# Kernel optimization log

Measured on AMD Instinct MI355X. Metric: run time of the kernel, lower is better.

The kernel has to match this reference:

```python
"""One inference step of a hybrid decoder layer stack (Hymba-style parallel head groups).

Each layer: RMSNorm -> single combined input projection whose columns are partitioned
between two parallel head groups reading the same normalised input:
  A) Griffin RG-LRU recurrent group (12 heads x 128): gelu gate branch * RG-LRU(conv4(x_a))
  B) short gated convolution group (8 channel groups x 128): B * conv3(C * v)
Each group output gets a per-head RMSNorm; the outputs are concatenated and sent through
ONE output projection, added to the residual. Then RMSNorm -> gated MLP whose gate branch
passes a causal depthwise width-3 convolution before GeLU (ConvFFN), residual add.
A final RMSNorm closes the trunk. 16 learned meta tokens are prepended to prompt sequences.

Inputs:
  x_prompt        (BATCH, SEQ, D_MODEL)
  x_sample        (DEC_BATCH, DEC_SEQ, D_MODEL)
  state_lru_h     (DEPTH, DEC_BATCH, D_A)              RG-LRU hidden state
  state_lru_conv  (DEPTH, DEC_BATCH, CONV_A-1, D_A)    last 3 pre-conv rows of RG-LRU branch
  state_sconv     (DEPTH, DEC_BATCH, CONV_B-1, D_B)    last 2 rows of C*v (short-conv input)
  state_ffn_conv  (DEPTH, DEC_BATCH, CONV_F-1, D_FF)   last 2 up-projected gate rows of ConvFFN
  meta_tokens     (N_META, D_MODEL)
  per-layer weights stacked on a leading DEPTH axis, g_final (D_MODEL,)

Output tuple:
  y_prompt            (BATCH, SEQ, D_MODEL)
  y_sample            (DEC_BATCH, DEC_SEQ, D_MODEL)
  new_p_lru_h         (DEPTH, BATCH, D_A)
  new_p_lru_conv      (DEPTH, BATCH, CONV_A-1, D_A)
  new_p_sconv         (DEPTH, BATCH, CONV_B-1, D_B)
  new_p_ffn_conv      (DEPTH, BATCH, CONV_F-1, D_FF)
  new_s_lru_h         (DEPTH, DEC_BATCH, D_A)
  new_s_lru_conv      (DEPTH, DEC_BATCH, CONV_A-1, D_A)
  new_s_sconv         (DEPTH, DEC_BATCH, CONV_B-1, D_B)
  new_s_ffn_conv      (DEPTH, DEC_BATCH, CONV_F-1, D_FF)
"""
import jax, jax.numpy as jnp
from jax import lax

D_MODEL = 2048
BATCH = 4
SEQ = 2048
DEPTH = 1
DEC_BATCH = 128
DEC_SEQ = 8

N_META = 16
D_A = 1536
LRU_BLOCK = 128
N_LRU_BLOCKS = D_A // LRU_BLOCK
CONV_A = 4
LRU_C = 8.0
D_B = 1024
N_SC_GROUPS = 8
CONV_B = 3
D_MIX = D_A + D_B
D_IN = 2 * D_A + 3 * D_B
D_FF = 3 * D_MODEL
CONV_F = 3
EPS = 1e-6


def rmsnorm(x, g):
    xf = x.astype(jnp.float32)
    ms = jnp.mean(xf * xf, axis=-1, keepdims=True)
    return (xf * lax.rsqrt(ms + EPS) * g.astype(jnp.float32)).astype(x.dtype)


def group_rmsnorm(y, g, n_groups):
    shp = y.shape
    yf = y.astype(jnp.float32).reshape(shp[:-1] + (n_groups, shp[-1] // n_groups))
    ms = jnp.mean(yf * yf, axis=-1, keepdims=True)
    yn = (yf * lax.rsqrt(ms + EPS)).reshape(shp)
    return (yn * g.astype(jnp.float32)).astype(y.dtype)


def causal_dwconv(x, buf, w):
    width = w.shape[0]
    t_len = x.shape[1]
    xp = jnp.concatenate([buf.astype(x.dtype), x], axis=1)
    w = w.astype(x.dtype)
    y = xp[:, 0:t_len] * w[0]
    for k in range(1, width):
        y = y + xp[:, k:k + t_len] * w[k]
    return y, xp[:, t_len:]


def rg_lru(x, h0, w_gate_a, b_gate_a, w_gate_x, b_gate_x, lam):
    bsz, t_len, _ = x.shape
    xf = x.astype(jnp.float32)
    xb = xf.reshape(bsz, t_len, N_LRU_BLOCKS, LRU_BLOCK)
    r = jax.nn.sigmoid(jnp.einsum("btnk,nkj->btnj", xb, w_gate_a.astype(jnp.float32)).reshape(bsz, t_len, D_A)
                       + b_gate_a.astype(jnp.float32))
    i = jax.nn.sigmoid(jnp.einsum("btnk,nkj->btnj", xb, w_gate_x.astype(jnp.float32)).reshape(bsz, t_len, D_A)
                       + b_gate_x.astype(jnp.float32))
    log_a = -LRU_C * r * jax.nn.softplus(-lam.astype(jnp.float32))
    a = jnp.exp(log_a)
    u = jnp.sqrt(-jnp.expm1(2.0 * log_a)) * (i * xf)

    def step(h, au):
        a_t, u_t = au
        h = a_t * h + u_t
        return h, h

    h_last, hs = lax.scan(step, h0.astype(jnp.float32),
                          (jnp.swapaxes(a, 0, 1), jnp.swapaxes(u, 0, 1)))
    return jnp.swapaxes(hs, 0, 1), h_last


def hybrid_layer(x, st_h, st_rconv, st_sconv, st_fconv,
                 g_mix, w_in, conv_a_w, conv_a_b, w_gate_a, b_gate_a, w_gate_x, b_gate_x,
                 lru_lambda, conv_b_w, g_out_a, g_out_b, w_o, g_ffn, w_up, conv_f_w,
                 conv_f_b, w_down):
    xn = rmsnorm(x, g_mix)
    z = jnp.einsum("btd,de->bte", xn, w_in)
    xa, ga, gb, gc, vb = jnp.split(z, [D_A, 2 * D_A, 2 * D_A + D_B, 2 * D_A + 2 * D_B], axis=-1)
    xa_c, new_rconv = causal_dwconv(xa, st_rconv, conv_a_w)
    xa_c = xa_c + conv_a_b
    hs, new_h = rg_lru(xa_c, st_h, w_gate_a, b_gate_a, w_gate_x, b_gate_x, lru_lambda)
    y_a = jax.nn.gelu(ga) * hs.astype(x.dtype)
    u = gc * vb
    uc, new_sconv = causal_dwconv(u, st_sconv, conv_b_w)
    y_b = gb * uc
    y_mix = jnp.concatenate([group_rmsnorm(y_a, g_out_a, N_LRU_BLOCKS),
                             group_rmsnorm(y_b, g_out_b, N_SC_GROUPS)], axis=-1)
    x = x + jnp.einsum("bte,ed->btd", y_mix, w_o)
    xn2 = rmsnorm(x, g_ffn)
    up = jnp.einsum("btd,df->btf", xn2, w_up)
    gate, val = jnp.split(up, [D_FF], axis=-1)
    gate_c, new_fconv = causal_dwconv(gate, st_fconv, conv_f_w)
    hid = jax.nn.gelu(gate_c + conv_f_b) * val
    x = x + jnp.einsum("btf,fd->btd", hid, w_down)
    return x, new_h, new_rconv, new_sconv, new_fconv


def setup_inputs(seed: int = 0) -> dict:
    key = jax.random.key(seed)
    ks = jax.random.split(key, 32)
    f32 = jnp.float32
    L = DEPTH

    def nrm(k, shape, scale):
        return jax.random.normal(k, shape, f32) * scale

    a0 = jax.random.uniform(ks[15], (L, D_A), f32, 0.9, 0.999)
    return {
        "x_prompt": nrm(ks[0], (BATCH, SEQ, D_MODEL), 1.0),
        "x_sample": nrm(ks[1], (DEC_BATCH, DEC_SEQ, D_MODEL), 1.0),
        "state_lru_h": nrm(ks[2], (L, DEC_BATCH, D_A), 0.5),
        "state_lru_conv": nrm(ks[3], (L, DEC_BATCH, CONV_A - 1, D_A), 1.0),
        "state_sconv": nrm(ks[4], (L, DEC_BATCH, CONV_B - 1, D_B), 1.0),
        "state_ffn_conv": nrm(ks[5], (L, DEC_BATCH, CONV_F - 1, D_FF), 1.0),
        "meta_tokens": nrm(ks[6], (N_META, D_MODEL), 1.0),
        "g_mix": 1.0 + nrm(ks[7], (L, D_MODEL), 0.02),
        "w_in": nrm(ks[8], (L, D_MODEL, D_IN), D_MODEL ** -0.5),
        "conv_a_w": nrm(ks[9], (L, CONV_A, D_A), CONV_A ** -0.5),
        "conv_a_b": nrm(ks[10], (L, D_A), 0.02),
        "w_gate_a": nrm(ks[11], (L, N_LRU_BLOCKS, LRU_BLOCK, LRU_BLOCK), LRU_BLOCK ** -0.5),
        "b_gate_a": nrm(ks[12], (L, D_A), 0.02),
        "w_gate_x": nrm(ks[13], (L, N_LRU_BLOCKS, LRU_BLOCK, LRU_BLOCK), LRU_BLOCK ** -0.5),
        "b_gate_x": nrm(ks[14], (L, D_A), 0.02),
        "lru_lambda": jnp.log(a0) - jnp.log1p(-a0),
        "conv_b_w": nrm(ks[16], (L, CONV_B, D_B), CONV_B ** -0.5),
        "g_out_a": 1.0 + nrm(ks[17], (L, D_A), 0.02),
        "g_out_b": 1.0 + nrm(ks[18], (L, D_B), 0.02),
        "w_o": nrm(ks[19], (L, D_MIX, D_MODEL), D_MIX ** -0.5),
        "g_ffn": 1.0 + nrm(ks[20], (L, D_MODEL), 0.02),
        "w_up": nrm(ks[21], (L, D_MODEL, 2 * D_FF), D_MODEL ** -0.5),
        "conv_f_w": nrm(ks[22], (L, CONV_F, D_FF), CONV_F ** -0.5),
        "conv_f_b": nrm(ks[23], (L, D_FF), 0.02),
        "w_down": nrm(ks[24], (L, D_FF, D_MODEL), D_FF ** -0.5),
        "g_final": 1.0 + nrm(ks[25], (D_MODEL,), 0.02),
    }


def reference(x_prompt, x_sample, state_lru_h, state_lru_conv, state_sconv, state_ffn_conv,
              meta_tokens, g_mix, w_in, conv_a_w, conv_a_b, w_gate_a, b_gate_a, w_gate_x,
              b_gate_x, lru_lambda, conv_b_w, g_out_a, g_out_b, w_o, g_ffn, w_up, conv_f_w,
              conv_f_b, w_down, g_final):
    dt = x_prompt.dtype
    meta = jnp.broadcast_to(meta_tokens.astype(dt)[None], (BATCH, N_META, D_MODEL))
    xp = jnp.concatenate([meta, x_prompt], axis=1)
    xs = x_sample
    zero_h = jnp.zeros((BATCH, D_A), jnp.float32)
    zero_rconv = jnp.zeros((BATCH, CONV_A - 1, D_A), dt)
    zero_sconv = jnp.zeros((BATCH, CONV_B - 1, D_B), dt)
    zero_fconv = jnp.zeros((BATCH, CONV_F - 1, D_FF), dt)

    p_h, p_rc, p_sc, p_fc = [], [], [], []
    s_h, s_rc, s_sc, s_fc = [], [], [], []
    for l in range(DEPTH):
        lw = (g_mix[l], w_in[l], conv_a_w[l], conv_a_b[l], w_gate_a[l], b_gate_a[l],
              w_gate_x[l], b_gate_x[l], lru_lambda[l], conv_b_w[l], g_out_a[l], g_out_b[l],
              w_o[l], g_ffn[l], w_up[l], conv_f_w[l], conv_f_b[l], w_down[l])
        xp, h1, rc1, sc1, fc1 = hybrid_layer(xp, zero_h, zero_rconv, zero_sconv, zero_fconv, *lw)
        xs, h2, rc2, sc2, fc2 = hybrid_layer(xs, state_lru_h[l], state_lru_conv[l],
                                             state_sconv[l], state_ffn_conv[l], *lw)
        p_h.append(h1); p_rc.append(rc1); p_sc.append(sc1); p_fc.append(fc1)
        s_h.append(h2); s_rc.append(rc2); s_sc.append(sc2); s_fc.append(fc2)

    y_prompt = rmsnorm(xp, g_final)[:, N_META:]
    y_sample = rmsnorm(xs, g_final)
    return (y_prompt, y_sample,
            jnp.stack(p_h), jnp.stack(p_rc), jnp.stack(p_sc), jnp.stack(p_fc),
            jnp.stack(s_h), jnp.stack(s_rc), jnp.stack(s_sc), jnp.stack(s_fc))
```

## Files before the change

### kernel.hip

```cpp
#include <hip/hip_runtime.h>
#include <cstdio>

#ifndef REP_MASK
#define REP_MASK 0x00
#endif
#ifndef MK_N_LAUNCHES
#define MK_N_LAUNCHES 1
#endif

#define LAS __attribute__((address_space(3)))
#define CAS __attribute__((address_space(4)))
typedef unsigned short bf16_t;
typedef short bf16x8 __attribute__((ext_vector_type(8)));
typedef float f32x4 __attribute__((ext_vector_type(4)));
typedef unsigned u32x4 __attribute__((ext_vector_type(4)));
typedef unsigned u32x2 __attribute__((ext_vector_type(2)));

constexpr int D = 2048, NMETA = 16, SEQ = 2048, TP = SEQ + NMETA, NB = 4, MPR = NB * TP;
constexpr int NS = 128, TS = 8, MSR = NS * TS, M = MPR + MSR;
constexpr int MP = 9472;
constexpr int DA = 1536, DB = 1024, DIN = 6144, DMIX = 2560, DFF = 6144, NH = 12;
constexpr float EPS = 1e-6f;
constexpr int NCH = 33;
constexpr size_t O_YP = 0, O_YS = O_YP + (size_t)NB * SEQ * D, O_PH = O_YS + (size_t)MSR * D, O_PRC = O_PH + NB * DA,
                 O_PSC = O_PRC + NB * 3 * DA, O_PFC = O_PSC + NB * 2 * DB, O_SH = O_PFC + NB * 2 * DFF, O_SRC = O_SH + NS * DA,
                 O_SSC = O_SRC + (size_t)NS * 3 * DA, O_SFC = O_SSC + (size_t)NS * 2 * DB, O_END = O_SFC + (size_t)NS * 2 * DFF;
constexpr size_t MiB = 1u << 20;
constexpr int CW_TK6 = 4096, CTL_WORDS = 4096 + 256 * 64;
constexpr int P6_SPLIT = 6, P4_SPLIT = 4, CW_TK4 = CW_TK6 + 64 * 64;
constexpr int GRID = 256;
constexpr size_t WS_WIN = 1 * MiB;
constexpr size_t WS_WO = WS_WIN + (size_t)DIN * D * 2;
constexpr size_t WS_WUP = WS_WO + (size_t)D * DMIX * 2;
constexpr size_t WS_WDN = WS_WUP + (size_t)2 * DFF * D * 2;
constexpr size_t WS_WG = WS_WDN + (size_t)D * DFF * 2;
constexpr size_t WS_XB = WS_WG + (size_t)2 * NH * 128 * 128 * 2;
constexpr size_t XB_ROWS = 9600;
constexpr size_t WS_Z = WS_XB + XB_ROWS * D * 2;
constexpr size_t WS_YM = WS_Z + (size_t)MP * DIN * 2;
constexpr size_t WS_RS1 = WS_YM + (size_t)MP * DMIX * 2;
constexpr size_t WS_SSQ = WS_RS1 + (size_t)MP * 4;
constexpr size_t WS_TOT = WS_SSQ + (size_t)MP * 32 * 4;
constexpr size_t WS_LA = WS_TOT + (size_t)NB * NCH * DA * 2 * 4;
constexpr size_t WS_UU = WS_LA + (size_t)MPR * DA * 2;
constexpr size_t WS_END = WS_UU + (size_t)MPR * DA * 2;

struct Params;
typedef const CAS Params& PRef;
struct Params {
    const float *x_prompt, *x_sample, *st_h, *st_rc, *st_sc, *st_fc, *meta, *g_mix, *w_in, *conv_a_w, *conv_a_b, *w_gate_a, *b_gate_a,
        *w_gate_x, *b_gate_x, *lam, *conv_b_w, *g_out_a, *g_out_b, *w_o, *g_ffn, *w_up, *conv_f_w, *conv_f_b, *w_down, *g_final;
    float* out; unsigned char* ws; int ph_lo, ph_hi;
};

__device__ __forceinline__ unsigned cvt_pk_bf16(float lo, float hi) { unsigned r; asm volatile("v_cvt_pk_bf16_f32 %0, %1, %2" : "=v"(r) : "v"(lo), "v"(hi)); return r; }
__device__ __forceinline__ float bf_lo(unsigned w) { return __builtin_bit_cast(float, w << 16); }
__device__ __forceinline__ float bf_hi(unsigned w) { return __builtin_bit_cast(float, w & 0xffff0000u); }
__device__ __forceinline__ void unpack8(const u32x4 w, float (&f)[8]) { f[0] = bf_lo(w.x); f[1] = bf_hi(w.x); f[2] = bf_lo(w.y); f[3] = bf_hi(w.y); f[4] = bf_lo(w.z); f[5] = bf_hi(w.z); f[6] = bf_lo(w.w); f[7] = bf_hi(w.w); }
__device__ __forceinline__ u32x4 pack8(const float (&f)[8]) { u32x4 w; w.x = cvt_pk_bf16(f[0], f[1]); w.y = cvt_pk_bf16(f[2], f[3]); w.z = cvt_pk_bf16(f[4], f[5]); w.w = cvt_pk_bf16(f[6], f[7]); return w; }
__device__ __forceinline__ float wave_sum(float v) {
#pragma unroll
    for (int o = 1; o < 64; o <<= 1) v += __shfl_xor(v, o);
    return v;
}
__device__ __forceinline__ float sum16(float v) {
    v += __shfl_xor(v, 1); v += __shfl_xor(v, 2); v += __shfl_xor(v, 4); v += __shfl_xor(v, 8); return v;
}
__device__ __forceinline__ float sigmoidf_(float x) { return __builtin_amdgcn_rcpf(1.0f + __expf(-x)); }
__device__ __forceinline__ float gelu_tanh(float x) {
    constexpr float K1 = -2.0f * 0.7978845608028654f * 1.4426950408889634f, K2 = K1 * 0.044715f;
    const float t = x * __builtin_fmaf(x * x, K2, K1);
    return x * __builtin_amdgcn_rcpf(1.0f + __builtin_amdgcn_exp2f(t));
}
__device__ __forceinline__ int opaque_tid() { int t = threadIdx.x; asm volatile("" : "+v"(t)); return t; }
typedef float f32x2 __attribute__((ext_vector_type(2)));
__device__ __forceinline__ f32x2 gelu_mul2(f32x2 g, f32x2 v) {
    constexpr float K1 = -2.0f * 0.7978845608028654f * 1.4426950408889634f, K2 = K1 * 0.044715f;
    const f32x2 t = g * ((g * g) * K2 + K1);
    f32x2 e; e.x = __builtin_amdgcn_exp2f(t.x); e.y = __builtin_amdgcn_exp2f(t.y);
    const f32x2 d = e + 1.0f;
    f32x2 r; r.x = __builtin_amdgcn_rcpf(d.x); r.y = __builtin_amdgcn_rcpf(d.y);
    return (g * v) * r;
}
template <int CTRL> __device__ __forceinline__ float dppf(float old, float src) {
    return __builtin_bit_cast(float, __builtin_amdgcn_update_dpp(__builtin_bit_cast(int, old), __builtin_bit_cast(int, src), CTRL, 0xF, 0xF, false));
}
__device__ __forceinline__ void row_decode(int r, int& is_s, int& seq, int& t) {
    if (r < MPR) { seq = (r >= TP) + (r >= 2 * TP) + (r >= 3 * TP); t = r - seq * TP; is_s = 0; }
    else { const int q = r - MPR; seq = q >> 3; t = q & 7; is_s = 1; }
}
__device__ __forceinline__ const float* x_row_ptr(const float* xp, const float* xs, const float* meta, int r) {
    int is_s, seq, t; row_decode(r, is_s, seq, t);
    if (is_s) return xs + (size_t)(r - MPR) * D;
    return t < NMETA ? meta + (size_t)t * D : xp + ((size_t)seq * SEQ + (t - NMETA)) * D;
}
__device__ __forceinline__ float* y_row_ptr(float* out, int r) {
    if (r >= M) return nullptr;
    int is_s, seq, t; row_decode(r, is_s, seq, t);
    if (is_s) return out + O_YS + (size_t)(r - MPR) * D;
    return t < NMETA ? nullptr : out + O_YP + ((size_t)seq * SEQ + (t - NMETA)) * D;
}

namespace pg8 {
constexpr int BM = 256, BK = 64, HALF = 128, HTB = HALF * BK * 2, STAGE_BYTES = 8 * HTB, NXCD = 8, WGM = 2;
__host__ __device__ __forceinline__ int lds_byte(int r, int c) { const int st = (r >> 4) * 2 + (c >> 5), rr = r & 15, cc = c & 31, ob = rr * 64 + cc * 2; return st * 1024 + (ob ^ (((ob >> 9) & 1) << 5)); }
__host__ __device__ __forceinline__ void stage_rc(int b, int& R, int& C) { const int st = b / 1024, sb = b % 1024, swz = sb ^ (((sb >> 9) & 1) << 5); R = (st >> 1) * 16 + swz / 64; C = (st & 1) * 32 + (swz % 64) / 2; }
struct Unit { int pm, pn, kb, nk, piece, lu, idx; };
struct Gemm { const bf16_t* A; const bf16_t* Bt; int nM, nN, K; size_t a_tstep, a_hstep; };
struct StaticOrder {
    int nM, nN, nwg, G, c, nt, split, nfull, nleft, limit = 1 << 20, first = 0;
    __device__ __forceinline__ void init(int nM_, int nN_, int G_, int c_, int nt_, int split_) { nM = nM_; nN = nN_; nwg = nM * nN; G = G_; c = c_; nt = nt_; nfull = (nwg / G) * G; nleft = nwg - nfull;
        split = (split_ > 1 && nleft > 0 && nleft * split_ <= G && (nt / split_) * split_ == nt && ((nt / split_) & 1) == 0) ? split_ : 1; }
    __device__ __forceinline__ void map(int L, Unit& u) const {
        int wgid = L; { const int q = nwg / NXCD, r = nwg % NXCD, xcd = wgid % NXCD, off = wgid / NXCD; wgid = (xcd < r ? xcd * (q + 1) : r * (q + 1) + (xcd - r) * q) + off; }
        const int nig = WGM * nN, gid = wgid / nig, rem = wgid - gid * nig, fm = gid * WGM, glast = nM % WGM;
        if (nM - fm >= WGM || glast == 0) { u.pm = fm + (rem & (WGM - 1)); u.pn = rem / WGM; }
        else { u.pm = fm + rem % glast; u.pn = rem / glast; }
    }
    __device__ __forceinline__ bool next(int i, Unit& u) const {
        u.kb = 0; u.nk = nt; u.piece = -1; u.lu = 0; u.idx = i;
        i += first; if (i >= limit) return false;
        const long L = (long)i * G + c;
        if (L < nfull || split == 1) { if (L >= nwg) return false; map((int)L, u); return true; }
        if (L >= nfull + G || c >= nleft * split) return false;
        u.lu = c % nleft; u.piece = c / nleft; u.nk = nt / split; u.kb = u.piece * u.nk; map(nfull + u.lu, u); return true;
    }
};

constexpr int SLAB_SLOTS = 6;
template <int P, int A, int Mi>
__device__ __forceinline__ void reduce_rowgroup(f32x4 (&acc)[2][2][4][2], const unsigned char* slab0, int tid, int nsl) {
    const unsigned char* sp = slab0 + (size_t)((A * 4 + Mi) * SLAB_SLOTS) * 16384 + tid * 16;
#pragma unroll
    for (int b = 0; b < 2; ++b) {
        f32x4 s0 = (f32x4){0.f, 0.f, 0.f, 0.f}, s1 = s0;
#pragma unroll
        for (int src = 0; src < SLAB_SLOTS; ++src) {
            if (src == P) { s0 += acc[A][b][Mi][0]; s1 += acc[A][b][Mi][1]; }
            else if (src < 4 || src < nsl) { float f[8]; unpack8(*(const u32x4*)(sp + (size_t)src * 16384 + b * 8192), f); s0 += (f32x4){f[0], f[1], f[2], f[3]}; s1 += (f32x4){f[4], f[5], f[6], f[7]}; }
        }
        acc[A][b][Mi][0] = s0; acc[A][b][Mi][1] = s1;
    }
}
template <class Epi, bool FFNMAP, bool ALIGN_EPI, bool SP2>
__device__ __forceinline__ void gemm_phase(LAS unsigned char* lds, const Gemm g, const StaticOrder& S, const Epi& E, float* slabs, unsigned* tickets, bool dry = false) {
    int tid = threadIdx.x; asm volatile("" : "+v"(tid));
    const int wid = __builtin_amdgcn_readfirstlane(tid >> 6), lane = tid & 63, wr = wid >> 2, wc = wid & 3, fr = lane & 15, fq = lane >> 4;
    const int K = g.K;
    unsigned voffA[2], voffB[2];
#pragma unroll
    for (int i = 0; i < 2; ++i) { int R, C; stage_rc(tid * 16 + i * 8192, R, C); const int Ra = FFNMAP ? (126 * (R >> 6) + 4 * (R & 15) + ((R >> 4) & 3)) : R;
        voffA[i] = (unsigned)(Ra * K + C) * 2u; voffB[i] = (unsigned)(R * K + C) * 2u; }
    const size_t kstep = (size_t)(BK * 2);
    const size_t hstepA = g.a_hstep, tstepA = g.a_tstep;
    const size_t hstepB = (size_t)HALF * K * 2, tstepB = 2 * hstepB;
    const unsigned ldsw = (unsigned)wid * 1024u;
    const int aoff = lds_byte(wr * 64 + fr, fq * 8), boff = lds_byte(wc * 32 + fr, fq * 8);
#define PG8_SA(b, h) (((b) * 2 + (h)) * HTB)
#define PG8_SB(b, h) ((4 + (b) * 2 + (h)) * HTB)
#define PG8_STAGE(bufoff, gbase, voff) do { _Pragma("unroll") for (int _i = 0; _i < 2; ++_i) \
        __builtin_amdgcn_global_load_lds((const unsigned*)((const char*)(gbase) + (voff)[_i]), (LAS unsigned*)(lds + (bufoff) + ldsw + _i * 8192), 16, 0, 0); } while (0)
#define PG8_LDA(dst, b, h) do { _Pragma("unroll") for (int m = 0; m < 4; ++m) _Pragma("unroll") for (int k = 0; k < 2; ++k) dst[m][k] = *(const LAS bf16x8*)(lds + PG8_SA(b, h) + aoff + m * 2048 + k * 1024); } while (0)
#define PG8_LDB(dst, b, h) do { _Pragma("unroll") for (int n = 0; n < 2; ++n) _Pragma("unroll") for (int k = 0; k < 2; ++k) dst[n][k] = *(const LAS bf16x8*)(lds + PG8_SB(b, h) + boff + n * 2048 + k * 1024); } while (0)
#define PG8_MMA(ai, bj, At, Bt) do { __builtin_amdgcn_s_setprio(1); _Pragma("unroll") for (int m = 0; m < 4; ++m) _Pragma("unroll") for (int n = 0; n < 2; ++n) _Pragma("unroll") for (int k = 0; k < 2; ++k) \
        acc[ai][bj][m][n] = __builtin_amdgcn_mfma_f32_16x16x32_bf16(Bt[n][k], At[m][k], acc[ai][bj][m][n], 0, 0, 0); __builtin_amdgcn_s_setprio(0); } while (0)
#define PG8_WAIT_V(n) asm volatile("s_waitcnt vmcnt(" #n ")" ::: "memory")
#define PG8_WAIT_L(n) asm volatile("s_waitcnt lgkmcnt(" #n ")" ::: "memory")
#define PG8_BAR __builtin_amdgcn_s_barrier()
#define PG8_SCHED __builtin_amdgcn_sched_barrier(0)
    Unit cur, nxt; int ui = 0;
    if (!S.next(0, cur)) return;
    f32x4 acc[2][2][4][2];
#pragma unroll
    for (int a = 0; a < 2; ++a)
#pragma unroll
        for (int b = 0; b < 2; ++b)
#pragma unroll
            for (int m = 0; m < 4; ++m)
#pragma unroll
                for (int n = 0; n < 2; ++n) acc[a][b][m][n] = (f32x4){0.f, 0.f, 0.f, 0.f};
    bf16x8 At[4][2], B0[2][2], B1[2][2];
    const char* cA = (const char*)g.A + (size_t)cur.pm * tstepA + (size_t)cur.kb * kstep; const char* cB = (const char*)g.Bt + (size_t)cur.pn * tstepB + (size_t)cur.kb * kstep;
    if constexpr (SP2) {
        PG8_STAGE(PG8_SB(0, 0), cB, voffB); PG8_STAGE(PG8_SB(0, 1), cB + hstepB, voffB); PG8_STAGE(PG8_SA(0, 0), cA, voffA); PG8_STAGE(PG8_SA(0, 1), cA + hstepA, voffA);
        if (wr == 1) PG8_BAR;
        PG8_WAIT_V(2); PG8_BAR;
        PG8_STAGE(PG8_SB(1, 0), cB + kstep, voffB); PG8_STAGE(PG8_SA(1, 0), cA + kstep, voffA); PG8_STAGE(PG8_SB(1, 1), cB + hstepB + kstep, voffB);
        PG8_WAIT_V(6); PG8_BAR;
    } else {
        PG8_STAGE(PG8_SB(0, 0), cB, voffB); PG8_STAGE(PG8_SA(0, 0), cA, voffA); PG8_STAGE(PG8_SB(0, 1), cB + hstepB, voffB); PG8_STAGE(PG8_SA(0, 1), cA + hstepA, voffA);
        if (wr == 1) PG8_BAR;
        PG8_WAIT_V(4); PG8_BAR;
        PG8_STAGE(PG8_SB(1, 0), cB + kstep, voffB); PG8_STAGE(PG8_SA(1, 0), cA + kstep, voffA); PG8_STAGE(PG8_SB(1, 1), cB + hstepB + kstep, voffB);
        PG8_WAIT_V(6); PG8_BAR;
    }
    for (;;) {
        const bool has_next = S.next(ui + 1, nxt);
        const char* nA = has_next ? (const char*)g.A + (size_t)nxt.pm * tstepA + (size_t)nxt.kb * kstep : cA; const char* nB = has_next ? (const char*)g.Bt + (size_t)nxt.pn * tstepB + (size_t)nxt.kb * kstep : cB;
        const int nt = cur.nk;
        for (int t = 0; t < nt; t += 2) {
            const bool last = (t == nt - 2);
            const char* a1 = cA + (size_t)(t + 1) * kstep;
            const char* a2 = last ? nA : cA + (size_t)(t + 2) * kstep; const char* b2 = last ? nB : cB + (size_t)(t + 2) * kstep;
            const char* a3 = a2 + kstep; const char* b3 = b2 + kstep;
            if constexpr (SP2) {
            PG8_LDB(B0, 0, 0); PG8_LDB(B1, 0, 1); PG8_SCHED; PG8_LDA(At, 0, 0); PG8_STAGE(PG8_SA(1, 1), a1 + hstepA, voffA);
            PG8_WAIT_V(8); PG8_WAIT_L(0); PG8_BAR; PG8_MMA(0, 0, At, B0); PG8_MMA(0, 1, At, B1); PG8_BAR; PG8_SCHED;
            PG8_LDA(At, 0, 1); PG8_STAGE(PG8_SB(0, 0), b2, voffB); PG8_STAGE(PG8_SB(0, 1), b2 + hstepB, voffB); PG8_STAGE(PG8_SA(0, 0), a2, voffA);
            PG8_WAIT_V(8); PG8_WAIT_L(0); PG8_BAR; PG8_MMA(1, 0, At, B0); PG8_MMA(1, 1, At, B1); PG8_BAR; PG8_SCHED;
            PG8_LDB(B0, 1, 0); PG8_LDB(B1, 1, 1); PG8_SCHED; PG8_LDA(At, 1, 0); PG8_STAGE(PG8_SA(0, 1), a2 + hstepA, voffA);
            PG8_WAIT_V(8); PG8_WAIT_L(0); PG8_BAR; PG8_MMA(0, 0, At, B0); PG8_MMA(0, 1, At, B1); PG8_BAR; PG8_SCHED;
            PG8_LDA(At, 1, 1); PG8_STAGE(PG8_SB(1, 0), b3, voffB); PG8_STAGE(PG8_SB(1, 1), b3 + hstepB, voffB); PG8_STAGE(PG8_SA(1, 0), a3, voffA);
            PG8_WAIT_V(8); PG8_WAIT_L(0); PG8_BAR; PG8_MMA(1, 0, At, B0); PG8_MMA(1, 1, At, B1); PG8_BAR; PG8_SCHED;
            } else {
            PG8_LDB(B0, 0, 0); PG8_SCHED; PG8_LDA(At, 0, 0); PG8_STAGE(PG8_SA(1, 1), a1 + hstepA, voffA);
            PG8_WAIT_L(8); PG8_BAR; PG8_WAIT_L(0); PG8_MMA(0, 0, At, B0); PG8_BAR; PG8_SCHED;
            PG8_LDB(B1, 0, 1); PG8_STAGE(PG8_SB(0, 0), b2, voffB);
            PG8_BAR; PG8_WAIT_L(0); PG8_MMA(0, 1, At, B1); PG8_BAR;
            PG8_LDA(At, 0, 1); PG8_STAGE(PG8_SA(0, 0), a2, voffA);
            PG8_BAR; PG8_WAIT_L(0); PG8_MMA(1, 0, At, B0); PG8_BAR; PG8_SCHED;
            PG8_STAGE(PG8_SB(0, 1), b2 + hstepB, voffB);
            PG8_WAIT_V(6); PG8_BAR; PG8_MMA(1, 1, At, B1); PG8_BAR;
            PG8_LDB(B0, 1, 0); PG8_SCHED; PG8_LDA(At, 1, 0); PG8_STAGE(PG8_SA(0, 1), a2 + hstepA, voffA);
            PG8_WAIT_L(8); PG8_BAR; PG8_WAIT_L(0); PG8_MMA(0, 0, At, B0); PG8_BAR; PG8_SCHED;
            PG8_LDB(B1, 1, 1); PG8_STAGE(PG8_SB(1, 0), b3, voffB);
            PG8_BAR; PG8_WAIT_L(0); PG8_MMA(0, 1, At, B1); PG8_BAR;
            PG8_LDA(At, 1, 1); PG8_STAGE(PG8_SA(1, 0), a3, voffA);
            PG8_BAR; PG8_WAIT_L(0); PG8_MMA(1, 0, At, B0); PG8_BAR; PG8_SCHED;
            PG8_STAGE(PG8_SB(1, 1), b3 + hstepB, voffB);
            PG8_WAIT_V(6); PG8_BAR; PG8_MMA(1, 1, At, B1); PG8_BAR;
            }
        }
        if constexpr (ALIGN_EPI) { if (wr == 0) PG8_BAR; }
        if (cur.piece < 0 && !dry) E(acc, cur, wr, wc, fr, fq);
        if (!has_next) break;
#pragma unroll
        for (int a = 0; a < 2; ++a)
#pragma unroll
            for (int b = 0; b < 2; ++b)
#pragma unroll
                for (int m = 0; m < 4; ++m)
#pragma unroll
                    for (int n = 0; n < 2; ++n) acc[a][b][m][n] = (f32x4){0.f, 0.f, 0.f, 0.f};
        cur = nxt; cA = nA; cB = nB; ++ui;
        if constexpr (ALIGN_EPI) { if (wr == 1) PG8_BAR; }
    }
    PG8_WAIT_V(0);
    if constexpr (!ALIGN_EPI) { if (wr == 0) PG8_BAR; }
    PG8_BAR;
    if constexpr (Epi::SPLIT) {
    if (cur.piece >= 0 && !dry) {
        unsigned char* slab0 = (unsigned char*)slabs + (size_t)cur.lu * (8 * SLAB_SLOTS * 16384);
        {
            const __amdgpu_buffer_rsrc_t rs = __builtin_amdgcn_make_buffer_rsrc((void*)slab0, (short)0, 8 * SLAB_SLOTS * 16384, 0x00020000);
#pragma unroll
            for (int a = 0; a < 2; ++a)
#pragma unroll
                for (int m = 0; m < 4; ++m) {
                    const int gq = a * 4 + m;
                    if ((gq >> 1) != cur.piece) {
#pragma unroll
                        for (int b = 0; b < 2; ++b) { const f32x4 v0 = acc[a][b][m][0], v1 = acc[a][b][m][1];
                            u32x4 w; w.x = cvt_pk_bf16(v0[0], v0[1]); w.y = cvt_pk_bf16(v0[2], v0[3]); w.z = cvt_pk_bf16(v1[0], v1[1]); w.w = cvt_pk_bf16(v1[2], v1[3]);
                            __builtin_amdgcn_raw_buffer_store_b128(w, rs, (gq * SLAB_SLOTS + cur.piece) * 16384 + b * 8192 + tid * 16, 0, 16); }
                    }
                }
        }
        asm volatile("s_waitcnt vmcnt(0)" ::: "memory");
        __syncthreads();
        const int nsl = S.split;
        if (tid == 0) {
            __hip_atomic_fetch_add(tickets + 64 * cur.lu, 1u, __ATOMIC_RELAXED, __HIP_MEMORY_SCOPE_AGENT);
            if (cur.piece < 4) {
                unsigned sp = 0;
                while (__hip_atomic_load(tickets + 64 * cur.lu, __ATOMIC_RELAXED, __HIP_MEMORY_SCOPE_AGENT) < (unsigned)nsl) { __builtin_amdgcn_s_sleep(2); if (++sp > (1u << 20)) break; }
                __builtin_amdgcn_fence(__ATOMIC_ACQUIRE, "agent"); asm volatile("s_waitcnt vmcnt(0)" ::: "memory");
            }
        }
        __syncthreads();
        if (cur.piece < 4) {
            switch (cur.piece) {
                case 0: reduce_rowgroup<0, 0, 0>(acc, slab0, tid, nsl); reduce_rowgroup<0, 0, 1>(acc, slab0, tid, nsl); break;
                case 1: reduce_rowgroup<1, 0, 2>(acc, slab0, tid, nsl); reduce_rowgroup<1, 0, 3>(acc, slab0, tid, nsl); break;
                case 2: reduce_rowgroup<2, 1, 0>(acc, slab0, tid, nsl); reduce_rowgroup<2, 1, 1>(acc, slab0, tid, nsl); break;
                default: reduce_rowgroup<3, 1, 2>(acc, slab0, tid, nsl); reduce_rowgroup<3, 1, 3>(acc, slab0, tid, nsl); break;
            }
            E(acc, cur, wr, wc, fr, fq, 3u << (2 * cur.piece));
        }
    }
    }
#undef PG8_SA
#undef PG8_SB
#undef PG8_STAGE
#undef PG8_LDA
#undef PG8_LDB
#undef PG8_MMA
#undef PG8_WAIT_V
#undef PG8_WAIT_L
#undef PG8_BAR
#undef PG8_SCHED
}
}

typedef f32x4 Acc[2][2][4][2];

struct EpiZ {
    static constexpr bool SPLIT = false;
    const LAS float* rstab; bf16_t* z; float* out;
    __device__ __forceinline__ void operator()(const Acc& acc, const pg8::Unit& u, int wr, int wc, int fr, int fq) const {
        asm volatile("" : "+v"(fr), "+v"(fq));
        const int col0 = u.pn * 256 + wc * 32 + 8 * fq;
#pragma unroll
        for (int ai = 0; ai < 2; ++ai)
#pragma unroll
            for (int m = 0; m < 4; ++m) {
                const int r = u.pm * 256 + ai * 128 + wr * 64 + m * 16 + fr;
                if (r < M) {
                    const float rs = rstab[u.idx * 256 + ai * 128 + wr * 64 + m * 16 + fr];
                    int is_s, seq, t; row_decode(r, is_s, seq, t);
                    float* so = nullptr;
                    if (u.pn < 6) { if (is_s) { if (t >= TS - 3) so = out + O_SRC + ((size_t)seq * 3 + (t - (TS - 3))) * DA; } else { if (t >= TP - 3) so = out + O_PRC + ((size_t)seq * 3 + (t - (TP - 3))) * DA; } }
#pragma unroll
                    for (int bj = 0; bj < 2; ++bj) {
                        const f32x4 v0 = acc[ai][bj][m][0] * rs, v1 = acc[ai][bj][m][1] * rs;
                        u32x4 w; w.x = cvt_pk_bf16(v0[0], v0[1]); w.y = cvt_pk_bf16(v0[2], v0[3]); w.z = cvt_pk_bf16(v1[0], v1[1]); w.w = cvt_pk_bf16(v1[2], v1[3]);
                        *(u32x4*)(z + (size_t)r * DIN + col0 + bj * 128) = w;
                        if (so) { *(f32x4*)(so + col0 + bj * 128) = v0; *(f32x4*)(so + col0 + bj * 128 + 4) = v1; }
                    }
                }
            }
    }
};
__device__ __forceinline__ void rstd1_table(const float* rstd1, LAS float* tab, const pg8::StaticOrder& S) {
    const int tid = opaque_tid(), q = tid & 255;
    pg8::Unit u;
    for (int i = tid >> 8; S.next(i, u); i += 2) { const int r = u.pm * 256 + q; tab[i * 256 + q] = r < M ? rstd1[r] : 0.f; }
}
struct EpiX1 {
    static constexpr bool SPLIT = true;
    bf16_t* xb; float* ssq;
    __device__ __forceinline__ void operator()(const Acc& acc, const pg8::Unit& u, int wr, int wc, int fr, int fq, unsigned gmask = 0xffu) const {
        asm volatile("" : "+v"(fr), "+v"(fq));
        const int col0 = u.pn * 256 + wc * 32 + 8 * fq;
#pragma unroll
        for (int ai = 0; ai < 2; ++ai) {
            if (!((gmask >> (ai * 4)) & 0xfu)) continue;
            u32x4 xv[4][2];
#pragma unroll
            for (int m = 0; m < 4; ++m) {
                const int r = u.pm * 256 + ai * 128 + wr * 64 + m * 16 + fr;
                const bf16_t* xr = xb + (size_t)(r < M ? r : 0) * D + col0;
#pragma unroll
                for (int bj = 0; bj < 2; ++bj) xv[m][bj] = *(const u32x4*)(xr + bj * 128);
            }
#pragma unroll
            for (int m = 0; m < 4; ++m) {
                if (!((gmask >> (ai * 4 + m)) & 1u)) continue;
                const int r = u.pm * 256 + ai * 128 + wr * 64 + m * 16 + fr;
                const bool valid = r < M;
                float ss = 0.f;
#pragma unroll
                for (int bj = 0; bj < 2; ++bj) {
                    float xf[8]; unpack8(xv[m][bj], xf);
                    const f32x4 a0 = acc[ai][bj][m][0], a1 = acc[ai][bj][m][1];
                    const f32x4 v0 = (f32x4){a0[0] + xf[0], a0[1] + xf[1], a0[2] + xf[2], a0[3] + xf[3]}, v1 = (f32x4){a1[0] + xf[4], a1[1] + xf[5], a1[2] + xf[6], a1[3] + xf[7]};
                    ss += (v0[0] * v0[0] + v0[1] * v0[1]) + (v0[2] * v0[2] + v0[3] * v0[3]) + (v1[0] * v1[0] + v1[1] * v1[1]) + (v1[2] * v1[2] + v1[3] * v1[3]);
                    if (valid) { u32x4 w; w.x = cvt_pk_bf16(v0[0], v0[1]); w.y = cvt_pk_bf16(v0[2], v0[3]); w.z = cvt_pk_bf16(v1[0], v1[1]); w.w = cvt_pk_bf16(v1[2], v1[3]);
                        *(u32x4*)(xb + (size_t)r * D + col0 + bj * 128) = w; }
                }
                ss += __shfl_xor(ss, 16); ss += __shfl_xor(ss, 32);
                if (valid && fq == 0) ssq[(size_t)r * 32 + u.pn * 4 + wc] = ss;
            }
        }
    }
};
struct EpiOut {
    static constexpr bool SPLIT = true;
    const bf16_t* x1b; bf16_t* x2b;
    __device__ __forceinline__ void operator()(const Acc& acc, const pg8::Unit& u, int wr, int wc, int fr, int fq, unsigned gmask = 0xffu) const {
        asm volatile("" : "+v"(fr), "+v"(fq));
        const int col0 = u.pn * 256 + wc * 32 + 8 * fq;
#pragma unroll
        for (int ai = 0; ai < 2; ++ai) {
            if (!((gmask >> (ai * 4)) & 0xfu)) continue;
            u32x4 xv[4][2];
#pragma unroll
            for (int m = 0; m < 4; ++m) {
                const int r = u.pm * 256 + ai * 128 + wr * 64 + m * 16 + fr;
                const bf16_t* xr = x1b + (size_t)(r < M ? r : 0) * D + col0;
#pragma unroll
                for (int bj = 0; bj < 2; ++bj) xv[m][bj] = *(const u32x4*)(xr + bj * 128);
            }
#pragma unroll
            for (int m = 0; m < 4; ++m) {
                if (!((gmask >> (ai * 4 + m)) & 1u)) continue;
                const int r = u.pm * 256 + ai * 128 + wr * 64 + m * 16 + fr;
                if (r < M) {
#pragma unroll
                    for (int bj = 0; bj < 2; ++bj) {
                        float xf[8]; unpack8(xv[m][bj], xf);
                        const f32x4 a0 = acc[ai][bj][m][0], a1 = acc[ai][bj][m][1];
                        u32x4 w; w.x = cvt_pk_bf16(a0[0] + xf[0], a0[1] + xf[1]); w.y = cvt_pk_bf16(a0[2] + xf[2], a0[3] + xf[3]); w.z = cvt_pk_bf16(a1[0] + xf[4], a1[1] + xf[5]); w.w = cvt_pk_bf16(a1[2] + xf[6], a1[3] + xf[7]);
                        *(u32x4*)(x2b + (size_t)r * D + col0 + bj * 128) = w;
                    }
                }
            }
        }
    }
};
struct EpiFFN {
    static constexpr bool SPLIT = false;
    const float* st_fc; bf16_t* hid; float* out; const LAS float* rstab; const LAS float* wtab;
    template <bool PLAIN>
    __device__ __forceinline__ void body(Acc& acc, const pg8::Unit& u, int wr, int wc, int fr, int fq, int gbase, int f0,
                                         const f32x4 (&wv)[4][2]) const {
#pragma unroll
        for (int ai = 0; ai < 2; ++ai) {
            f32x4 s3[2], s2[2];
#pragma unroll
            for (int n = 0; n < 2; ++n)
#pragma unroll
                for (int e = 0; e < 4; ++e) {
                    const float o3 = ai == 0 ? 0.f : dppf<0x121>(0.f, acc[0][0][3][n][e]), o2 = ai == 0 ? 0.f : dppf<0x121>(0.f, acc[0][0][2][n][e]);
                    s3[n][e] = dppf<0x111>(o3, acc[ai][0][3][n][e]); s2[n][e] = dppf<0x111>(o2, acc[ai][0][2][n][e]);
                }
#pragma unroll
            for (int m = 0; m < 4; ++m) {
                const int j = 64 * ai + 4 * fr + m, r = gbase + j;
                const f32x4 c0 = acc[ai][0][m][0], c1 = acc[ai][0][m][1];
                f32x4 p1a = m == 0 ? s3[0] : acc[ai][0][m == 0 ? 0 : m - 1][0], p1b = m == 0 ? s3[1] : acc[ai][0][m == 0 ? 0 : m - 1][1];
                f32x4 p2a = m == 0 ? s2[0] : (m == 1 ? s3[0] : acc[ai][0][m < 2 ? 0 : m - 2][0]), p2b = m == 0 ? s2[1] : (m == 1 ? s3[1] : acc[ai][0][m < 2 ? 0 : m - 2][1]);
                bool valid = j >= 2;
                int is_s = 0, seq = 0, t = 2;
                if constexpr (!PLAIN) {
                    valid = valid && (r < M);
                    row_decode(valid ? r : 0, is_s, seq, t);
                    if (valid && t < 2) {
                        f32x4 s0a = (f32x4){0.f, 0.f, 0.f, 0.f}, s0b = s0a, s1a = s0a, s1b = s0a;
                        if (is_s) { const float* sp = st_fc + (size_t)seq * 2 * DFF + f0; s0a = *(const f32x4*)sp; s0b = *(const f32x4*)(sp + 4); s1a = *(const f32x4*)(sp + DFF); s1b = *(const f32x4*)(sp + DFF + 4); }
                        if (t == 0) { p1a = s1a; p1b = s1b; p2a = s0a; p2b = s0b; } else { p2a = s1a; p2b = s1b; }
                    }
                }
                const f32x4 ga = wv[0][0] * p2a + wv[1][0] * p1a + wv[2][0] * c0 + wv[3][0], gb = wv[0][1] * p2b + wv[1][1] * p1b + wv[2][1] * c1 + wv[3][1];
                const f32x4 va = acc[ai][1][m][0], vb = acc[ai][1][m][1];
                if (valid) {
                    u32x4 w;
                    const f32x2 h0 = gelu_mul2((f32x2){ga[0], ga[1]}, (f32x2){va[0], va[1]}), h1 = gelu_mul2((f32x2){ga[2], ga[3]}, (f32x2){va[2], va[3]});
                    const f32x2 h2 = gelu_mul2((f32x2){gb[0], gb[1]}, (f32x2){vb[0], vb[1]}), h3 = gelu_mul2((f32x2){gb[2], gb[3]}, (f32x2){vb[2], vb[3]});
                    w.x = cvt_pk_bf16(h0.x, h0.y); w.y = cvt_pk_bf16(h1.x, h1.y); w.z = cvt_pk_bf16(h2.x, h2.y); w.w = cvt_pk_bf16(h3.x, h3.y);
                    *(u32x4*)(hid + (size_t)r * DFF + f0) = w;
                    if constexpr (!PLAIN) {
                        const int T = is_s ? TS : TP;
                        if (t >= T - 2) { float* so = out + (is_s ? O_SFC : O_PFC) + ((size_t)seq * 2 + (t - (T - 2))) * DFF + f0; *(f32x4*)so = c0; *(f32x4*)(so + 4) = c1; }
                    }
                }
            }
            __builtin_amdgcn_sched_barrier(0);
        }
    }
    __device__ __forceinline__ void operator()(Acc& acc, const pg8::Unit& u, int wr, int wc, int fr, int fq) const {
        asm volatile("" : "+v"(fr), "+v"(fq));
        const int gbase = 252 * u.pm - 2 + 126 * wr;
        const int f0 = 128 * u.pn + 32 * wc + 8 * fq;
        const LAS float* wt = wtab + u.idx * 512 + 32 * wc + 8 * fq;
        f32x4 wv[4][2];
#pragma unroll
        for (int k = 0; k < 4; ++k) { wv[k][0] = *(const LAS f32x4*)(wt + 128 * k); wv[k][1] = *(const LAS f32x4*)(wt + 128 * k + 4); }
        const LAS float* rt = rstab + u.idx * 256 + wr * 128 + 4 * fr;
#pragma unroll
        for (int ai = 0; ai < 2; ++ai) {
            const f32x4 rs4 = *(const LAS f32x4*)(rt + 64 * ai);
#pragma unroll
            for (int m = 0; m < 4; ++m)
#pragma unroll
                for (int bj = 0; bj < 2; ++bj)
#pragma unroll
                    for (int n = 0; n < 2; ++n) acc[ai][bj][m][n] *= rs4[m];
        }
        const int lo = gbase, hi = gbase + 127;
        bool plain = hi < MPR && lo >= 0;
#pragma unroll
        for (int b2 = 0; b2 < NB; ++b2) { const int s0 = b2 * TP; if (lo <= s0 + 1 && hi >= s0) plain = false; if (lo <= s0 + TP - 1 && hi >= s0 + TP - 2) plain = false; }
        if (plain) body<true>(acc, u, wr, wc, fr, fq, gbase, f0, wv); else body<false>(acc, u, wr, wc, fr, fq, gbase, f0, wv);
    }
};
__device__ __forceinline__ void ffn_rstd_table(const float* ssq, const float* cw, const float* cb, LAS float* tab, LAS float* wtab, const pg8::StaticOrder& S) {
    const int tid = opaque_tid(), q = tid >> 1, half = tid & 1;
    pg8::Unit u;
    for (int i = 0; S.next(i, u); ++i) {
        { const int k = tid >> 7, c = tid & 127, f = 128 * u.pn + c; wtab[i * 512 + tid] = k < 3 ? cw[k * DFF + f] : cb[f]; }
        int r = 252 * u.pm - 2 + 126 * (q >> 7) + (q & 127); r = r < 0 ? 0 : (r >= M ? M - 1 : r);
        const float* sp = ssq + (size_t)r * 32 + 16 * half;
        const f32x4 a = *(const f32x4*)sp, b = *(const f32x4*)(sp + 4), c = *(const f32x4*)(sp + 8), d = *(const f32x4*)(sp + 12);
        float sm = (((a[0] + a[1]) + (a[2] + a[3])) + ((b[0] + b[1]) + (b[2] + b[3]))) + (((c[0] + c[1]) + (c[2] + c[3])) + ((d[0] + d[1]) + (d[2] + d[3])));
        sm += __shfl_xor(sm, 1);
        if (half == 0) tab[i * 256 + q] = __builtin_amdgcn_rsqf(sm * (1.0f / D) + EPS);
    }
}

__device__ __forceinline__ int invperm32(int q) { return 16 * ((q >> 2) & 1) + 4 * (q >> 3) + (q & 3); }
__device__ __forceinline__ void p0_transpose_item(const float* W, int K, int N, const float* kscale, bf16_t* WT, int mode, LAS float* scr, int item, int lane) {
    const int nblk = N / 32, kb = item / nblk, nb = item % nblk, k0 = 64 * kb, n0 = 32 * nb;
    float v[32];
    const float* src = W + (size_t)(k0 + (lane >> 5)) * N + n0 + (lane & 31);
#pragma unroll
    for (int i = 0; i < 32; ++i) v[i] = __builtin_nontemporal_load(src + (size_t)(2 * i) * N);
#pragma unroll
    for (int i = 0; i < 32; ++i) scr[(2 * i + (lane >> 5)) * 33 + (lane & 31)] = v[i];
    asm volatile("s_waitcnt lgkmcnt(0)" ::: "memory");
    int rbase = n0;
    if (mode == 1) { const int bj = n0 >= DFF ? 1 : 0, f = n0 - bj * DFF; rbase = 256 * (f >> 7) + 128 * bj + (f & 96); }
    const int c = lane & 7;
    f32x4 ks0 = (f32x4){1.f, 1.f, 1.f, 1.f}, ks1 = ks0;
    if (kscale) { ks0 = *(const f32x4*)(kscale + k0 + 8 * c); ks1 = *(const f32x4*)(kscale + k0 + 8 * c + 4); }
#pragma unroll
    for (int j = 0; j < 4; ++j) { const int n = (lane >> 3) + 8 * j; const LAS float* sp = scr + (8 * c) * 33 + n;
        u32x4 o; o.x = cvt_pk_bf16(sp[0 * 33] * ks0[0], sp[1 * 33] * ks0[1]); o.y = cvt_pk_bf16(sp[2 * 33] * ks0[2], sp[3 * 33] * ks0[3]);
        o.z = cvt_pk_bf16(sp[4 * 33] * ks1[0], sp[5 * 33] * ks1[1]); o.w = cvt_pk_bf16(sp[6 * 33] * ks1[2], sp[7 * 33] * ks1[3]);
        *(u32x4*)(WT + (size_t)(rbase + (mode == 2 ? n : invperm32(n))) * K + k0 + 8 * c) = o; }
    asm volatile("s_waitcnt lgkmcnt(0)" ::: "memory");
}
constexpr int I_IN = (D / 64) * (DIN / 32), I_O = (DMIX / 64) * (D / 32), I_UP = (D / 64) * (2 * DFF / 32), I_DN = (DFF / 64) * (D / 32), I_G = 2 * NH * 8;
constexpr int IT_O = I_IN, IT_UP = IT_O + I_O, IT_DN = IT_UP + I_UP, IT_G = IT_DN + I_DN, IT_END = IT_G + I_G;
__device__ __forceinline__ void convert_items(PRef p, LAS unsigned char* lds, int rank, int nwaves, int lo, int hi) {
    const int tid_ = opaque_tid(), lane = tid_ & 63, wave = tid_ >> 6;
    unsigned char* ws = p.ws;
    LAS float* scr = (LAS float*)(lds + wave * 16384);
    for (int it = lo + rank; it < hi; it += nwaves) {
        int r = it;
        if (r < I_IN) { p0_transpose_item(p.w_in, D, DIN, p.g_mix, (bf16_t*)(ws + WS_WIN), 0, scr, r, lane); continue; } r -= I_IN;
        if (r < I_O) { p0_transpose_item(p.w_o, DMIX, D, nullptr, (bf16_t*)(ws + WS_WO), 0, scr, r, lane); continue; } r -= I_O;
        if (r < I_UP) { p0_transpose_item(p.w_up, D, 2 * DFF, p.g_ffn, (bf16_t*)(ws + WS_WUP), 1, scr, r, lane); continue; } r -= I_UP;
        if (r < I_DN) { p0_transpose_item(p.w_down, DFF, D, nullptr, (bf16_t*)(ws + WS_WDN), 0, scr, r, lane); continue; } r -= I_DN;
        { const int mat = r >> 3, sub = r & 7, gsel = mat / NH, n = mat % NH;
          p0_transpose_item((gsel ? p.w_gate_x : p.w_gate_a) + (size_t)n * 128 * 128, 128, 128, nullptr, (bf16_t*)(ws + WS_WG) + (size_t)mat * 128 * 128, 0, scr, sub, lane); }
    }
}
constexpr int P1_TAIL_WG0 = (888 % 256), P4_TAIL_WG0 = (296 % 256) * P4_SPLIT, IT_S1 = IT_O + 10600, IT_S2 = IT_S1 + 300, IT_S3 = IT_S2 + 2400;
__device__ __forceinline__ void phase0(PRef p, LAS unsigned char* lds, int G) {
    const int tid = opaque_tid(), lane = tid & 63, wave = tid >> 6;
    unsigned char* ws = p.ws;
    const int gw = blockIdx.x * 8 + wave, NGW = G * 8;
    convert_items(p, lds, gw, NGW, 0, IT_O);
    convert_items(p, lds, gw, NGW, IT_G, IT_END);
    { bf16_t* xb = (bf16_t*)(ws + WS_XB) + (size_t)16 * D; float* rstd1 = (float*)(ws + WS_RS1);
      for (int m = gw; m < M; m += NGW) {
          const f32x4* xr = (const f32x4*)x_row_ptr(p.x_prompt, p.x_sample, p.meta, m) + lane;
          f32x4 v[8]; float s = 0.f;
#pragma unroll
          for (int j = 0; j < 8; ++j) { v[j] = __builtin_nontemporal_load(xr + 64 * j); s += (v[j][0] * v[j][0] + v[j][1] * v[j][1]) + (v[j][2] * v[j][2] + v[j][3] * v[j][3]); }
          s = wave_sum(s);
          if (lane == 0) rstd1[m] = __builtin_amdgcn_rsqf(s * (1.0f / D) + EPS);
          u32x2* o = (u32x2*)(xb + (size_t)m * D) + lane;
#pragma unroll
          for (int j = 0; j < 8; ++j) { u32x2 w; w.x = cvt_pk_bf16(v[j][0], v[j][1]); w.y = cvt_pk_bf16(v[j][2], v[j][3]); o[64 * j] = w; }
      } }
}

__device__ __forceinline__ void branch_b(PRef p, int G) {
    const bf16_t* z = (const bf16_t*)(p.ws + WS_Z); bf16_t* ym = (bf16_t*)(p.ws + WS_YM);
    const int total = (M / 4) * 128;
    for (int idx = blockIdx.x * 512 + opaque_tid(); idx < total; idx += G * 512) {
        const int m0 = (idx >> 7) * 4, g = idx & 127, ch = 8 * g;
        int is_s, seq, t0; row_decode(m0, is_s, seq, t0);
        u32x4 rc[6], rv[6], rg[4];
#pragma unroll
        for (int k = 0; k < 6; ++k) {
            const int mm = (t0 - 2 + k >= 0) ? m0 - 2 + k : m0;
            rc[k] = *(const u32x4*)(z + (size_t)mm * DIN + 4096 + ch); rv[k] = *(const u32x4*)(z + (size_t)mm * DIN + 5120 + ch);
        }
#pragma unroll
        for (int k = 0; k < 4; ++k) rg[k] = *(const u32x4*)(z + (size_t)(m0 + k) * DIN + 3072 + ch);
        const f32x4 w0a = *(const f32x4*)(p.conv_b_w + ch), w0b = *(const f32x4*)(p.conv_b_w + ch + 4), w1a = *(const f32x4*)(p.conv_b_w + DB + ch), w1b = *(const f32x4*)(p.conv_b_w + DB + ch + 4),
                    w2a = *(const f32x4*)(p.conv_b_w + 2 * DB + ch), w2b = *(const f32x4*)(p.conv_b_w + 2 * DB + ch + 4), goa = *(const f32x4*)(p.g_out_b + ch), gob = *(const f32x4*)(p.g_out_b + ch + 4);
        float u[6][8];
#pragma unroll
        for (int k = 0; k < 6; ++k) {
            float a[8], b[8]; unpack8(rc[k], a); unpack8(rv[k], b);
#pragma unroll
            for (int e = 0; e < 8; ++e) u[k][e] = a[e] * b[e];
        }
        if (t0 == 0) {
#pragma unroll
            for (int k = 0; k < 2; ++k) {
                f32x4 a = (f32x4){0.f, 0.f, 0.f, 0.f}, b = a;
                if (is_s) { const float* sp = p.st_sc + ((size_t)seq * 2 + k) * DB + ch; a = *(const f32x4*)sp; b = *(const f32x4*)(sp + 4); }
#pragma unroll
                for (int e = 0; e < 4; ++e) { u[k][e] = a[e]; u[k][4 + e] = b[e]; }
            }
        }
        const int T = is_s ? TS : TP;
#pragma unroll
        for (int k = 0; k < 4; ++k) {
            float gb[8]; unpack8(rg[k], gb);
            float y[8]; float ss = 0.f;
#pragma unroll
            for (int e = 0; e < 8; ++e) {
                const float uc = (e < 4 ? w0a[e & 3] : w0b[e & 3]) * u[k][e] + (e < 4 ? w1a[e & 3] : w1b[e & 3]) * u[k + 1][e] + (e < 4 ? w2a[e & 3] : w2b[e & 3]) * u[k + 2][e];
                y[e] = gb[e] * uc; ss += y[e] * y[e];
            }
            ss = sum16(ss);
            const float rn = __builtin_amdgcn_rsqf(ss * (1.0f / 128.0f) + EPS);
#pragma unroll
            for (int e = 0; e < 8; ++e) y[e] = y[e] * rn * (e < 4 ? goa[e & 3] : gob[e & 3]);
            *(u32x4*)(ym + (size_t)(m0 + k) * DMIX + DA + ch) = pack8(y);
            const int t = t0 + k;
            if (t >= T - 2) { float* so = p.out + (is_s ? O_SSC : O_PSC) + ((size_t)seq * 2 + (t - (T - 2))) * DB + ch;
                *(f32x4*)so = (f32x4){u[k + 2][0], u[k + 2][1], u[k + 2][2], u[k + 2][3]}; *(f32x4*)(so + 4) = (f32x4){u[k + 2][4], u[k + 2][5], u[k + 2][6], u[k + 2][7]}; }
        }
    }
}

constexpr int LW_STRIDE = 272, L_WA = 0, L_WX = 128 * LW_STRIDE, L_CT = 2 * 128 * LW_STRIDE, L_LRU_END = L_CT + 9 * 128 * 4;
static_assert(L_LRU_END <= 131072, "mixer LDS");
constexpr int LRU_WG_PER_HEAD = 21, LRU_NSEG = 33, LRU_PITEMS = NB * LRU_NSEG, LRU_SBLK = 2, LRU_SITEMS = MSR / (16 * LRU_SBLK);
constexpr int LRU_IDLE_J0 = (LRU_PITEMS + 7) / 8;
static_assert(LRU_WG_PER_HEAD * 8 >= LRU_PITEMS + LRU_SITEMS, "waves per head");

template <int CTRL, int BANK> __device__ __forceinline__ float dppfb(float old, float src) {
    return __builtin_bit_cast(float, __builtin_amdgcn_update_dpp(__builtin_bit_cast(int, old), __builtin_bit_cast(int, src), CTRL, 0xF, BANK, false));
}
__device__ __forceinline__ float bcast15(float x, int lane) {
    return __builtin_bit_cast(float, __builtin_amdgcn_ds_bpermute(((lane & 48) | 15) << 2, __builtin_bit_cast(int, x)));
}
__device__ __forceinline__ void scan16(float& P, float& S) {
    float Sd, Pd;
    Sd = dppf<0x111>(0.f, S); Pd = dppf<0x111>(1.f, P); S = __builtin_fmaf(P, Sd, S); P *= Pd;
    Sd = dppf<0x112>(0.f, S); Pd = dppf<0x112>(1.f, P); S = __builtin_fmaf(P, Sd, S); P *= Pd;
    Sd = dppf<0x114>(0.f, S); Pd = dppf<0x114>(1.f, P); S = __builtin_fmaf(P, Sd, S); P *= Pd;
    Sd = dppf<0x118>(0.f, S); Pd = dppf<0x118>(1.f, P); S = __builtin_fmaf(P, Sd, S); P *= Pd;
}
__device__ __forceinline__ void scan16x2(float& P1, float& S1, float& P2, float& S2) {
    asm volatile(
        "s_nop 1\n\t"
        "v_fmac_f32_dpp %1, %1, %0 row_shr:1 row_mask:0xf bank_mask:0xf bound_ctrl:1\n\t"
        "v_fmac_f32_dpp %3, %3, %2 row_shr:1 row_mask:0xf bank_mask:0xf bound_ctrl:1\n\t"
        "v_mul_f32_dpp %0, %0, %0 row_shr:1 row_mask:0xf bank_mask:0xf\n\t"
        "v_mul_f32_dpp %2, %2, %2 row_shr:1 row_mask:0xf bank_mask:0xf\n\t"
        "v_fmac_f32_dpp %1, %1, %0 row_shr:2 row_mask:0xf bank_mask:0xf bound_ctrl:1\n\t"
        "v_fmac_f32_dpp %3, %3, %2 row_shr:2 row_mask:0xf bank_mask:0xf bound_ctrl:1\n\t"
        "v_mul_f32_dpp %0, %0, %0 row_shr:2 row_mask:0xf bank_mask:0xf\n\t"
        "v_mul_f32_dpp %2, %2, %2 row_shr:2 row_mask:0xf bank_mask:0xf\n\t"
        "v_fmac_f32_dpp %1, %1, %0 row_shr:4 row_mask:0xf bank_mask:0xf bound_ctrl:1\n\t"
        "v_fmac_f32_dpp %3, %3, %2 row_shr:4 row_mask:0xf bank_mask:0xf bound_ctrl:1\n\t"
        "v_mul_f32_dpp %0, %0, %0 row_shr:4 row_mask:0xf bank_mask:0xf\n\t"
        "v_mul_f32_dpp %2, %2, %2 row_shr:4 row_mask:0xf bank_mask:0xf\n\t"
        "v_fmac_f32_dpp %1, %1, %0 row_shr:8 row_mask:0xf bank_mask:0xf bound_ctrl:1\n\t"
        "v_fmac_f32_dpp %3, %3, %2 row_shr:8 row_mask:0xf bank_mask:0xf bound_ctrl:1\n\t"
        "v_mul_f32_dpp %0, %0, %0 row_shr:8 row_mask:0xf bank_mask:0xf\n\t"
        "v_mul_f32_dpp %2, %2, %2 row_shr:8 row_mask:0xf bank_mask:0xf\n\t"
        "s_nop 0"
        : "+v"(P1), "+v"(S1), "+v"(P2), "+v"(S2));
}
__device__ __forceinline__ void scan8(float& P, float& S, int t) {
    float Sd, Pd;
    Sd = dppf<0x111>(0.f, S); Pd = dppf<0x111>(1.f, P); if (t < 1) { Sd = 0.f; Pd = 1.f; } S = __builtin_fmaf(P, Sd, S); P *= Pd;
    Sd = dppf<0x112>(0.f, S); Pd = dppf<0x112>(1.f, P); if (t < 2) { Sd = 0.f; Pd = 1.f; } S = __builtin_fmaf(P, Sd, S); P *= Pd;
    Sd = dppfb<0x114, 0xA>(0.f, S); Pd = dppfb<0x114, 0xA>(1.f, P); S = __builtin_fmaf(P, Sd, S); P *= Pd;
}

template <int PASS, bool IS_S>
__device__ __forceinline__ void lru_wave_item(PRef p, LAS unsigned char* lds, int n, int b, int seg) {
    const int lane = opaque_tid() & 63, fr = lane & 15, fq = lane >> 4;
    const bf16_t* z = (const bf16_t*)(p.ws + WS_Z);
    bf16_t* ym = (bf16_t*)(p.ws + WS_YM);
    float* tot = (float*)(p.ws + WS_TOT);
    const LAS float* CT = (const LAS float*)(lds + L_CT) + 8 * fq;
    const int gch = n * 128 + 8 * fq;
    const int r0 = IS_S ? MPR + b * (16 * LRU_SBLK) : b * TP + seg * 64;
    const int nblk = IS_S ? LRU_SBLK : (seg == LRU_NSEG - 1 ? 1 : 4);
    float hin[4][8], Pt[4][8];
    u32x4 prevx[4];
#pragma unroll
    for (int ks = 0; ks < 4; ++ks) {
#pragma unroll
        for (int e = 0; e < 8; ++e) { hin[ks][e] = 0.f; Pt[ks][e] = 1.f; }
        prevx[ks] = (u32x4){0u, 0u, 0u, 0u};
    }
    if constexpr (!IS_S) {
        if (seg > 0) {
#pragma unroll
            for (int ks = 0; ks < 4; ++ks) prevx[ks] = *(const u32x4*)(z + (size_t)(r0 - 16 + fr) * DIN + gch + 32 * ks);
            if constexpr (PASS == 2) {
#pragma unroll 1
                for (int round = 0; round < 2; ++round) {
                    const int s = 16 * round + fr;
                    if (16 * round >= seg) break;
                    const bool have = s < seg;
                    const float* tp = tot + ((size_t)(b * LRU_NSEG + (have ? s : 0)) * 2) * DA + gch;
#pragma unroll
                    for (int ks = 0; ks < 4; ++ks) {
                        const f32x4 P0 = *(const f32x4*)(tp + 32 * ks), P1 = *(const f32x4*)(tp + 32 * ks + 4), S0 = *(const f32x4*)(tp + DA + 32 * ks), S1 = *(const f32x4*)(tp + DA + 32 * ks + 4);
#pragma unroll
                        for (int e = 0; e < 8; e += 2) {
                            float Pa = have ? (e < 4 ? P0[e & 3] : P1[e & 3]) : 1.f, Sa = have ? (e < 4 ? S0[e & 3] : S1[e & 3]) : 0.f;
                            float Pb = have ? (e < 4 ? P0[(e + 1) & 3] : P1[(e + 1) & 3]) : 1.f, Sb = have ? (e < 4 ? S0[(e + 1) & 3] : S1[(e + 1) & 3]) : 0.f;
                            scan16x2(Pa, Sa, Pb, Sb);
                            hin[ks][e] = __builtin_fmaf(bcast15(Pa, lane), hin[ks][e], bcast15(Sa, lane));
                            hin[ks][e + 1] = __builtin_fmaf(bcast15(Pb, lane), hin[ks][e + 1], bcast15(Sb, lane));
                        }
                    }
                }
            }
        }
    }
    u32x4 xnext[4];
    if constexpr (!IS_S) {
#pragma unroll
        for (int ks = 0; ks < 4; ++ks) xnext[ks] = *(const u32x4*)(z + (size_t)(r0 + fr) * DIN + gch + 32 * ks);
    }
#pragma unroll 1
    for (int blk = 0; blk < nblk; ++blk) {
        const int r = r0 + 16 * blk + fr;
        const int t8 = fr & 7, sq = (r - MPR) >> 3;
        u32x4 x4[4], g4[4];
#pragma unroll
        for (int ks = 0; ks < 4; ++ks) { if constexpr (IS_S) x4[ks] = *(const u32x4*)(z + (size_t)r * DIN + gch + 32 * ks); else x4[ks] = xnext[ks];
            if constexpr (PASS == 2) g4[ks] = *(const u32x4*)(z + (size_t)r * DIN + DA + gch + 32 * ks); }
        if constexpr (!IS_S) { const int rn_ = (blk + 1 < nblk) ? r + 16 : r;
#pragma unroll
          for (int ks = 0; ks < 4; ++ks) xnext[ks] = *(const u32x4*)(z + (size_t)rn_ * DIN + gch + 32 * ks); }
        float xc[4][8];
        bf16x8 bfrag[4];
#pragma unroll
        for (int ks = 0; ks < 4; ++ks) {
            float xf[8]; unpack8(x4[ks], xf);
            const f32x4 w0a = *(const LAS f32x4*)(CT + 0 * 128 + 32 * ks), w0b = *(const LAS f32x4*)(CT + 0 * 128 + 32 * ks + 4);
            const f32x4 w1a = *(const LAS f32x4*)(CT + 1 * 128 + 32 * ks), w1b = *(const LAS f32x4*)(CT + 1 * 128 + 32 * ks + 4);
            const f32x4 w2a = *(const LAS f32x4*)(CT + 2 * 128 + 32 * ks), w2b = *(const LAS f32x4*)(CT + 2 * 128 + 32 * ks + 4);
            const f32x4 w3a = *(const LAS f32x4*)(CT + 3 * 128 + 32 * ks), w3b = *(const LAS f32x4*)(CT + 3 * 128 + 32 * ks + 4);
            const f32x4 cba = *(const LAS f32x4*)(CT + 4 * 128 + 32 * ks), cbb = *(const LAS f32x4*)(CT + 4 * 128 + 32 * ks + 4);
            if constexpr (IS_S) {
                const float* sp = p.st_rc + (size_t)sq * 3 * DA + gch + 32 * ks;
                const f32x4 b0a = *(const f32x4*)sp, b0b = *(const f32x4*)(sp + 4), b1a = *(const f32x4*)(sp + DA), b1b = *(const f32x4*)(sp + DA + 4), b2a = *(const f32x4*)(sp + 2 * DA), b2b = *(const f32x4*)(sp + 2 * DA + 4);
#pragma unroll
                for (int e = 0; e < 8; ++e) {
                    const float bb0 = e < 4 ? b0a[e & 3] : b0b[e & 3], bb1 = e < 4 ? b1a[e & 3] : b1b[e & 3], bb2 = e < 4 ? b2a[e & 3] : b2b[e & 3];
                    const float s1 = dppf<0x111>(0.f, xf[e]), s2 = dppf<0x112>(0.f, xf[e]), s3 = dppf<0x113>(0.f, xf[e]);
                    const float x1 = t8 >= 1 ? s1 : bb2;
                    const float x2 = t8 >= 2 ? s2 : (t8 == 1 ? bb2 : bb1);
                    const float x3 = t8 >= 3 ? s3 : (t8 == 2 ? bb2 : (t8 == 1 ? bb1 : bb0));
                    const float w0 = e < 4 ? w0a[e & 3] : w0b[e & 3], w1 = e < 4 ? w1a[e & 3] : w1b[e & 3], w2 = e < 4 ? w2a[e & 3] : w2b[e & 3], w3 = e < 4 ? w3a[e & 3] : w3b[e & 3];
                    xc[ks][e] = (e < 4 ? cba[e & 3] : cbb[e & 3]) + w3 * xf[e] + w2 * x1 + w1 * x2 + w0 * x3;
                }
            } else {
                float pf[8]; unpack8(prevx[ks], pf);
#pragma unroll
                for (int e = 0; e < 8; e += 2) {
                    f32x2 x0, x1, x2, x3;
#pragma unroll
                    for (int q = 0; q < 2; ++q) {
                        x0[q] = xf[e + q];
                        x1[q] = dppf<0x111>(dppf<0x121>(0.f, pf[e + q]), xf[e + q]);
                        x2[q] = dppf<0x112>(dppf<0x122>(0.f, pf[e + q]), xf[e + q]);
                        x3[q] = dppf<0x113>(dppf<0x123>(0.f, pf[e + q]), xf[e + q]);
                    }
                    const int c = e & 3;
                    const f32x2 w0 = e < 4 ? (f32x2){w0a[c], w0a[c + 1]} : (f32x2){w0b[c], w0b[c + 1]}, w1 = e < 4 ? (f32x2){w1a[c], w1a[c + 1]} : (f32x2){w1b[c], w1b[c + 1]};
                    const f32x2 w2 = e < 4 ? (f32x2){w2a[c], w2a[c + 1]} : (f32x2){w2b[c], w2b[c + 1]}, w3 = e < 4 ? (f32x2){w3a[c], w3a[c + 1]} : (f32x2){w3b[c], w3b[c + 1]};
                    const f32x2 cbv = e < 4 ? (f32x2){cba[c], cba[c + 1]} : (f32x2){cbb[c], cbb[c + 1]};
                    const f32x2 r = cbv + w3 * x0 + w2 * x1 + w1 * x2 + w0 * x3;
                    xc[ks][e] = r.x; xc[ks][e + 1] = r.y;
                }
                prevx[ks] = x4[ks];
            }
            bfrag[ks] = __builtin_bit_cast(bf16x8, pack8(xc[ks]));
            if constexpr (IS_S) __builtin_amdgcn_sched_barrier(0);
        }
        f32x4 aa[8], ax[8];
#pragma unroll
        for (int nb = 0; nb < 8; ++nb) { aa[nb] = (f32x4){0.f, 0.f, 0.f, 0.f}; ax[nb] = (f32x4){0.f, 0.f, 0.f, 0.f}; }
#pragma unroll
        for (int ks = 0; ks < 4; ++ks)
#pragma unroll
            for (int nb = 0; nb < 8; ++nb) {
                const bf16x8 wa = *(const LAS bf16x8*)(lds + L_WA + (16 * nb + fr) * LW_STRIDE + (32 * ks + 8 * fq) * 2);
                const bf16x8 wx = *(const LAS bf16x8*)(lds + L_WX + (16 * nb + fr) * LW_STRIDE + (32 * ks + 8 * fq) * 2);
                aa[nb] = __builtin_amdgcn_mfma_f32_16x16x32_bf16(wa, bfrag[ks], aa[nb], 0, 0, 0);
                ax[nb] = __builtin_amdgcn_mfma_f32_16x16x32_bf16(wx, bfrag[ks], ax[nb], 0, 0, 0);
            }
        float y[4][8]; float ss = 0.f;
#pragma unroll
        for (int ks = 0; ks < 4; ++ks) {
            const f32x4 bga0 = *(const LAS f32x4*)(CT + 5 * 128 + 32 * ks), bga1 = *(const LAS f32x4*)(CT + 5 * 128 + 32 * ks + 4);
            const f32x4 bgx0 = *(const LAS f32x4*)(CT + 6 * 128 + 32 * ks), bgx1 = *(const LAS f32x4*)(CT + 6 * 128 + 32 * ks + 4);
            const f32x4 sp0 = *(const LAS f32x4*)(CT + 7 * 128 + 32 * ks), sp1 = *(const LAS f32x4*)(CT + 7 * 128 + 32 * ks + 4);
            float gav[8];
            if constexpr (PASS == 2) unpack8(g4[ks], gav);
            f32x4 h0a, h0b;
            if constexpr (IS_S) { const float* hp = p.st_h + (size_t)sq * DA + gch + 32 * ks; h0a = *(const f32x4*)hp; h0b = *(const f32x4*)(hp + 4); }
            float hv[8], Pv[8], Sv[8], lav[8];
#pragma unroll
            for (int e = 0; e < 8; e += 2) {
                const int nb = 2 * ks + (e >> 2), rg = e & 3;
                const f32x2 ba = e < 4 ? (f32x2){bga0[rg], bga0[rg + 1]} : (f32x2){bga1[rg], bga1[rg + 1]}, bx = e < 4 ? (f32x2){bgx0[rg], bgx0[rg + 1]} : (f32x2){bgx1[rg], bgx1[rg + 1]};
                const f32x2 spv = e < 4 ? (f32x2){sp0[rg], sp0[rg + 1]} : (f32x2){sp1[rg], sp1[rg + 1]};
                const f32x2 ta = (f32x2){aa[nb][rg], aa[nb][rg + 1]} * -1.4426950408889634f + ba, tx = (f32x2){ax[nb][rg], ax[nb][rg + 1]} * -1.4426950408889634f + bx;
                f32x2 ea, ex; ea.x = __builtin_amdgcn_exp2f(ta.x); ea.y = __builtin_amdgcn_exp2f(ta.y); ex.x = __builtin_amdgcn_exp2f(tx.x); ex.y = __builtin_amdgcn_exp2f(tx.y);
                ea = ea + 1.0f; ex = ex + 1.0f;
                f32x2 rr, ii; rr.x = __builtin_amdgcn_rcpf(ea.x); rr.y = __builtin_amdgcn_rcpf(ea.y); ii.x = __builtin_amdgcn_rcpf(ex.x); ii.y = __builtin_amdgcn_rcpf(ex.y);
                const f32x2 la = rr * spv;
                f32x2 a; a.x = __builtin_amdgcn_exp2f(la.x); a.y = __builtin_amdgcn_exp2f(la.y);
                const f32x2 om = 1.0f - a * a;
                f32x2 sq; sq.x = __builtin_amdgcn_sqrtf(om.x > 0.f ? om.x : 0.f); sq.y = __builtin_amdgcn_sqrtf(om.y > 0.f ? om.y : 0.f);
                const f32x2 uu = sq * (ii * (f32x2){xc[ks][e], xc[ks][e + 1]});
                Pv[e] = a.x; Pv[e + 1] = a.y; Sv[e] = uu.x; Sv[e + 1] = uu.y; lav[e] = la.x; lav[e + 1] = la.y;
            }
            if constexpr (PASS == 1 && !IS_S) {
                *(u32x4*)((bf16_t*)(p.ws + WS_LA) + (size_t)r * DA + gch + 32 * ks) = pack8(lav);
                *(u32x4*)((bf16_t*)(p.ws + WS_UU) + (size_t)r * DA + gch + 32 * ks) = pack8(Sv);
            }
            if constexpr (IS_S) {
#pragma unroll
                for (int e = 0; e < 8; ++e) { scan8(Pv[e], Sv[e], t8); hv[e] = __builtin_fmaf(Pv[e], e < 4 ? h0a[e & 3] : h0b[e & 3], Sv[e]); }
            } else {
#pragma unroll
                for (int e = 0; e < 8; e += 2) scan16x2(Pv[e], Sv[e], Pv[e + 1], Sv[e + 1]);
#pragma unroll
                for (int e = 0; e < 8; ++e) {
                    hv[e] = __builtin_fmaf(Pv[e], hin[ks][e], Sv[e]);
                    hin[ks][e] = bcast15(hv[e], lane);
                    if constexpr (PASS == 1) Pt[ks][e] *= bcast15(Pv[e], lane);
                }
            }
            if constexpr (PASS == 2) {
#pragma unroll
                for (int e = 0; e < 8; e += 2) { const f32x2 yy = gelu_mul2((f32x2){gav[e], gav[e + 1]}, (f32x2){hv[e], hv[e + 1]}); y[ks][e] = yy.x; y[ks][e + 1] = yy.y; ss += yy.x * yy.x + yy.y * yy.y; }
            }
            if constexpr (PASS == 2) {
                if (IS_S ? (t8 == 7) : (seg == LRU_NSEG - 1 && fr == 15)) {
                    float* ho = p.out + (IS_S ? O_SH + (size_t)sq * DA : O_PH + (size_t)b * DA) + gch + 32 * ks;
                    *(f32x4*)ho = (f32x4){hv[0], hv[1], hv[2], hv[3]}; *(f32x4*)(ho + 4) = (f32x4){hv[4], hv[5], hv[6], hv[7]};
                }
            }
        }
        if constexpr (PASS == 2) {
            ss += __shfl_xor(ss, 16); ss += __shfl_xor(ss, 32);
            const float rn = __builtin_amdgcn_rsqf(ss * (1.0f / 128.0f) + EPS);
#pragma unroll
            for (int ks = 0; ks < 4; ++ks) {
                const f32x4 g0 = *(const LAS f32x4*)(CT + 8 * 128 + 32 * ks), g1 = *(const LAS f32x4*)(CT + 8 * 128 + 32 * ks + 4);
                float o[8];
#pragma unroll
                for (int e = 0; e < 8; ++e) o[e] = y[ks][e] * rn * (e < 4 ? g0[e & 3] : g1[e & 3]);
                *(u32x4*)(ym + (size_t)r * DMIX + gch + 32 * ks) = pack8(o);
            }
        }
    }
    if constexpr (PASS == 1 && !IS_S) {
        if (fr == 0) {
            float* tp = tot + ((size_t)(b * LRU_NSEG + seg) * 2) * DA + gch;
#pragma unroll
            for (int ks = 0; ks < 4; ++ks) {
                *(f32x4*)(tp + 32 * ks) = (f32x4){Pt[ks][0], Pt[ks][1], Pt[ks][2], Pt[ks][3]}; *(f32x4*)(tp + 32 * ks + 4) = (f32x4){Pt[ks][4], Pt[ks][5], Pt[ks][6], Pt[ks][7]};
                *(f32x4*)(tp + DA + 32 * ks) = (f32x4){hin[ks][0], hin[ks][1], hin[ks][2], hin[ks][3]}; *(f32x4*)(tp + DA + 32 * ks + 4) = (f32x4){hin[ks][4], hin[ks][5], hin[ks][6], hin[ks][7]};
            }
        }
    }
}

__device__ __forceinline__ void lru_finish_item(PRef p, LAS unsigned char* lds, int n, int b, int seg) {
    const int lane = opaque_tid() & 63, fr = lane & 15, fq = lane >> 4;
    const bf16_t* z = (const bf16_t*)(p.ws + WS_Z);
    const bf16_t* lab = (const bf16_t*)(p.ws + WS_LA); const bf16_t* uub = (const bf16_t*)(p.ws + WS_UU);
    bf16_t* ym = (bf16_t*)(p.ws + WS_YM);
    const float* tot = (const float*)(p.ws + WS_TOT);
    const LAS float* CT = (const LAS float*)(lds + L_CT) + 8 * fq;
    const int gch = n * 128 + 8 * fq;
    const int r0 = b * TP + seg * 64;
    const int nblk = seg == LRU_NSEG - 1 ? 1 : 4;
    float hin[4][8];
#pragma unroll
    for (int ks = 0; ks < 4; ++ks)
#pragma unroll
        for (int e = 0; e < 8; ++e) hin[ks][e] = 0.f;
    u32x4 ln[4], un[4], gn[4];
#pragma unroll
    for (int ks = 0; ks < 4; ++ks) { ln[ks] = *(const u32x4*)(lab + (size_t)(r0 + fr) * DA + gch + 32 * ks); un[ks] = *(const u32x4*)(uub + (size_t)(r0 + fr) * DA + gch + 32 * ks);
        gn[ks] = *(const u32x4*)(z + (size_t)(r0 + fr) * DIN + DA + gch + 32 * ks); }
    if (seg > 0) {
#pragma unroll 1
        for (int round = 0; round < 2; ++round) {
            const int s = 16 * round + fr;
            if (16 * round >= seg) break;
            const bool have = s < seg;
            const float* tp = tot + ((size_t)(b * LRU_NSEG + (have ? s : 0)) * 2) * DA + gch;
#pragma unroll
            for (int ks = 0; ks < 4; ++ks) {
                const f32x4 P0 = *(const f32x4*)(tp + 32 * ks), P1 = *(const f32x4*)(tp + 32 * ks + 4), S0 = *(const f32x4*)(tp + DA + 32 * ks), S1 = *(const f32x4*)(tp + DA + 32 * ks + 4);
#pragma unroll
                for (int e = 0; e < 8; e += 2) {
                    float Pa = have ? (e < 4 ? P0[e & 3] : P1[e & 3]) : 1.f, Sa = have ? (e < 4 ? S0[e & 3] : S1[e & 3]) : 0.f;
                    float Pb = have ? (e < 4 ? P0[(e + 1) & 3] : P1[(e + 1) & 3]) : 1.f, Sb = have ? (e < 4 ? S0[(e + 1) & 3] : S1[(e + 1) & 3]) : 0.f;
                    scan16x2(Pa, Sa, Pb, Sb);
                    hin[ks][e] = __builtin_fmaf(bcast15(Pa, lane), hin[ks][e], bcast15(Sa, lane));
                    hin[ks][e + 1] = __builtin_fmaf(bcast15(Pb, lane), hin[ks][e + 1], bcast15(Sb, lane));
                }
            }
        }
    }
#pragma unroll 1
    for (int blk = 0; blk < nblk; ++blk) {
        const int r = r0 + 16 * blk + fr;
        u32x4 l4[4], u4[4], g4[4];
#pragma unroll
        for (int ks = 0; ks < 4; ++ks) { l4[ks] = ln[ks]; u4[ks] = un[ks]; g4[ks] = gn[ks]; }
        { const int rn_ = (blk + 1 < nblk) ? r + 16 : r;
#pragma unroll
          for (int ks = 0; ks < 4; ++ks) { ln[ks] = *(const u32x4*)(lab + (size_t)rn_ * DA + gch + 32 * ks); un[ks] = *(const u32x4*)(uub + (size_t)rn_ * DA + gch + 32 * ks);
              gn[ks] = *(const u32x4*)(z + (size_t)rn_ * DIN + DA + gch + 32 * ks); } }
        float y[4][8]; float ss = 0.f;
#pragma unroll
        for (int ks = 0; ks < 4; ++ks) {
            float Pv[8], Sv[8], gav[8], hv[8];
            unpack8(l4[ks], Pv); unpack8(u4[ks], Sv); unpack8(g4[ks], gav);
#pragma unroll
            for (int e = 0; e < 8; ++e) Pv[e] = __builtin_amdgcn_exp2f(Pv[e]);
#pragma unroll
            for (int e = 0; e < 8; e += 2) scan16x2(Pv[e], Sv[e], Pv[e + 1], Sv[e + 1]);
#pragma unroll
            for (int e = 0; e < 8; ++e) { hv[e] = __builtin_fmaf(Pv[e], hin[ks][e], Sv[e]); hin[ks][e] = bcast15(hv[e], lane); }
#pragma unroll
            for (int e = 0; e < 8; e += 2) { const f32x2 yy = gelu_mul2((f32x2){gav[e], gav[e + 1]}, (f32x2){hv[e], hv[e + 1]}); y[ks][e] = yy.x; y[ks][e + 1] = yy.y; ss += yy.x * yy.x + yy.y * yy.y; }
            if (seg == LRU_NSEG - 1 && fr == 15) {
                float* ho = p.out + O_PH + (size_t)b * DA + gch + 32 * ks;
                *(f32x4*)ho = (f32x4){hv[0], hv[1], hv[2], hv[3]}; *(f32x4*)(ho + 4) = (f32x4){hv[4], hv[5], hv[6], hv[7]};
            }
        }
        ss += __shfl_xor(ss, 16); ss += __shfl_xor(ss, 32);
        const float rn = __builtin_amdgcn_rsqf(ss * (1.0f / 128.0f) + EPS);
#pragma unroll
        for (int ks = 0; ks < 4; ++ks) {
            const f32x4 g0 = *(const LAS f32x4*)(CT + 8 * 128 + 32 * ks), g1 = *(const LAS f32x4*)(CT + 8 * 128 + 32 * ks + 4);
            float o[8];
#pragma unroll
            for (int e = 0; e < 8; ++e) o[e] = y[ks][e] * rn * (e < 4 ? g0[e & 3] : g1[e & 3]);
            *(u32x4*)(ym + (size_t)r * DMIX + gch + 32 * ks) = pack8(o);
        }
    }
}
template <int PASS>
__device__ __forceinline__ void mixer_phase(PRef p, LAS unsigned char* lds, int G) {
    const int tid = opaque_tid(), wave = __builtin_amdgcn_readfirstlane(tid >> 6);
    static_assert(NH * LRU_WG_PER_HEAD <= GRID, "one head group per workgroup");
    const int v = blockIdx.x, n = v / LRU_WG_PER_HEAD, jg = v % LRU_WG_PER_HEAD;
    const bool lru_wg = v < NH * LRU_WG_PER_HEAD && (PASS == 1 || jg < LRU_IDLE_J0);
    if (lru_wg) {
        __syncthreads();
        if (!(PASS == 2 && G == GRID && p.ph_lo <= 2))
        {
            const bf16_t* wg = (const bf16_t*)(p.ws + WS_WG);
            for (int i = tid; i < 2 * 128 * 16; i += 512) { const int g = i >> 11, row = (i >> 4) & 127, c16 = i & 15;
                *(LAS u32x4*)(lds + g * L_WX + row * LW_STRIDE + c16 * 16) = *(const u32x4*)(wg + (((size_t)g * NH + n) * 128 + row) * 128 + c16 * 8); }
            LAS float* CTw = (LAS float*)(lds + L_CT);
            for (int i = tid; i < 9 * 128; i += 512) { const int k = i >> 7, c = i & 127, ch = n * 128 + c;
                float vv;
                if (k < 4) vv = p.conv_a_w[k * DA + ch]; else if (k == 4) vv = p.conv_a_b[ch]; else if (k == 5) vv = -1.4426950408889634f * p.b_gate_a[ch]; else if (k == 6) vv = -1.4426950408889634f * p.b_gate_x[ch];
                else if (k == 7) vv = -8.0f * 1.4426950408889634f * log1pf(__expf(-p.lam[ch])); else vv = p.g_out_a[ch];
                CTw[i] = vv; }
        }
        __syncthreads();
        const int wi = jg * 8 + wave;
        if (wi < LRU_PITEMS) { if constexpr (PASS == 1) lru_wave_item<1, false>(p, lds, n, wi / LRU_NSEG, wi % LRU_NSEG); else lru_finish_item(p, lds, n, wi / LRU_NSEG, wi % LRU_NSEG); }
        else if (PASS == 1 && wi < LRU_PITEMS + LRU_SITEMS) lru_wave_item<2, true>(p, lds, n, wi - LRU_PITEMS, 0);
    } else if (G == GRID) {
        constexpr int NIDLE1 = GRID - NH * LRU_WG_PER_HEAD, PER_HEAD = LRU_WG_PER_HEAD - LRU_IDLE_J0, NIDLE2 = NIDLE1 + NH * PER_HEAD;
        const int idx = v >= NH * LRU_WG_PER_HEAD ? v - NH * LRU_WG_PER_HEAD : NIDLE1 + n * PER_HEAD + (jg - LRU_IDLE_J0);
        convert_items(p, lds, idx * 8 + wave, (PASS == 1 ? NIDLE1 : NIDLE2) * 8, PASS == 1 ? IT_S1 : IT_S2, PASS == 1 ? IT_S2 : IT_S3);
    }
    if (PASS == 1) { branch_b(p, G); if ((REP_MASK >> 11) & 1) branch_b(p, G); }
}

__device__ __forceinline__ void final_phase(PRef p, int G) {
    const int tid_ = opaque_tid(), lane = tid_ & 63, gw = blockIdx.x * 8 + (tid_ >> 6), NGW = G * 8;
    const bf16_t* x2b = (const bf16_t*)(p.ws + WS_YM);
    f32x4 gf[8];
#pragma unroll
    for (int j = 0; j < 8; ++j) gf[j] = ((const f32x4*)p.g_final)[lane + 64 * j];
    for (int o = gw; o < NB * SEQ + MSR; o += NGW) {
        const int r = o < NB * SEQ ? (o / SEQ) * TP + NMETA + (o % SEQ) : MPR + (o - NB * SEQ);
        const u32x2* xr = (const u32x2*)(x2b + (size_t)r * D) + lane;
        f32x4 v[8]; float s = 0.f;
#pragma unroll
        for (int j = 0; j < 8; ++j) { const u32x2 w = xr[64 * j]; v[j] = (f32x4){bf_lo(w.x), bf_hi(w.x), bf_lo(w.y), bf_hi(w.y)};
            s += (v[j][0] * v[j][0] + v[j][1] * v[j][1]) + (v[j][2] * v[j][2] + v[j][3] * v[j][3]); }
        s = wave_sum(s);
        const float rs = __builtin_amdgcn_rsqf(s * (1.0f / D) + EPS);
        f32x4* yo = (f32x4*)(p.out + (size_t)o * D) + lane;
#pragma unroll
        for (int j = 0; j < 8; ++j) __builtin_nontemporal_store(v[j] * rs * gf[j], yo + 64 * j);
    }
}

#define XB_TMO      128
#define XB_XCNT(j)  (256  + 64 * (j))
#define XB_XSUB(j)  (1280 + 64 * (j))
#define XB_XGEN(j)  (2304 + 64 * (j))
#define XB_TOP      3328
#define XB_TOPGEN   3392
#define XCD_BAR_WORDS 3456
#define XB_SPIN_CAP (1u << 18)
__device__ __forceinline__ unsigned xb_ld(unsigned* p)              { return __hip_atomic_load(p, __ATOMIC_RELAXED, __HIP_MEMORY_SCOPE_AGENT); }
__device__ __forceinline__ unsigned xb_add(unsigned* p, unsigned v) { return __hip_atomic_fetch_add(p, v, __ATOMIC_RELAXED, __HIP_MEMORY_SCOPE_AGENT); }
__device__ __forceinline__ unsigned xb_xcc_id() { return (unsigned)__builtin_amdgcn_s_getreg((3 << 11) | 20) & 0xFu; }
#define XB_SPIN(cond, bar) do { unsigned _sp = 0; while (cond) { __builtin_amdgcn_s_sleep(1); \
    if ((++_sp & 255u) == 0u) { if (xb_ld(&(bar)[XB_TMO])) break; if (_sp > XB_SPIN_CAP) { atomicAdd(&(bar)[XB_TMO], 1u); break; } } } } while (0)
struct XcdBarrier { unsigned* bar; unsigned x; volatile LAS unsigned* st; };
__device__ __forceinline__ XcdBarrier xcd_barrier_post(unsigned* bar, volatile LAS unsigned* st) {
    XcdBarrier b; b.bar = bar; b.x = xb_xcc_id(); b.st = st;
    if (threadIdx.x == 0) (void)xb_add(&bar[XB_XCNT(b.x)], 1u);
    return b;
}
__device__ __forceinline__ void xcd_barrier_complete(unsigned* bar, unsigned x, unsigned& nloc, unsigned& nx) {
    const unsigned G = gridDim.x * gridDim.y * gridDim.z;
    unsigned sum, cnt, mine, sp = 0u;
    for (;;) {
        sum = 0u; cnt = 0u; mine = 0u;
#pragma unroll
        for (unsigned j = 0; j < 16; ++j) { const unsigned c = xb_ld(&bar[XB_XCNT(j)]); sum += c; cnt += (c > 0u) ? 1u : 0u; mine = (j == x) ? c : mine; }
        if (sum == G) break;
        __builtin_amdgcn_s_sleep(1);
        if ((++sp & 255u) == 0u) { if (xb_ld(&bar[XB_TMO])) break; if (sp > XB_SPIN_CAP) { atomicAdd(&bar[XB_TMO], 1u); break; } }
    }
    nloc = mine > 0u ? mine : 1u; nx = cnt > 0u ? cnt : 1u;
}
__device__ __forceinline__ void xcd_barrier(const XcdBarrier& b) {
    asm volatile("s_waitcnt vmcnt(0)" ::: "memory");
    __syncthreads();
    if (threadIdx.x == 0) {
        unsigned* bar = b.bar;
        __builtin_amdgcn_s_waitcnt(0);
        unsigned nloc = b.st[0], nx = b.st[1];
        if (nloc == 0u) { xcd_barrier_complete(bar, b.x, nloc, nx); b.st[0] = nloc; b.st[1] = nx; }
        const unsigned old = xb_add(&bar[XB_XSUB(b.x)], 1u);
        const unsigned gen = old / nloc;
        if (old + 1u == (gen + 1u) * nloc) {
            __builtin_amdgcn_fence(__ATOMIC_RELEASE, "agent");
            asm volatile("s_waitcnt vmcnt(0)" ::: "memory");
            const unsigned og = xb_add(&bar[XB_TOP], 1u);
            const unsigned tg = og / nx;
            if (og + 1u == (tg + 1u) * nx) xb_add(&bar[XB_TOPGEN], 1u);
            else XB_SPIN(xb_ld(&bar[XB_TOPGEN]) == tg, bar);
            __builtin_amdgcn_fence(__ATOMIC_ACQUIRE, "agent");
            xb_add(&bar[XB_XGEN(b.x)], 1u);
            asm volatile("s_waitcnt vmcnt(0)" ::: "memory");
        } else {
            XB_SPIN(xb_ld(&bar[XB_XGEN(b.x)]) == gen, bar);
            __builtin_amdgcn_fence(__ATOMIC_ACQUIRE, "agent");
            asm volatile("s_waitcnt vmcnt(0)" ::: "memory");
        }
    }
    __syncthreads();
}

constexpr int LDS_BYTES = 131072 + 1024 + 8 * 1024 + 8 * 2048;
constexpr int N_PHASES = 8;
__global__ void __launch_bounds__(512, 2) hymba_fwd(Params p) {
    extern __shared__ __attribute__((aligned(16))) unsigned char lds_raw[];
    LAS unsigned char* lds = (LAS unsigned char*)lds_raw;
    constexpr int G = GRID;
    if ((int)gridDim.x != GRID) return;
    const CAS Params* kp = (const CAS Params*)__builtin_amdgcn_kernarg_segment_ptr();
#define P_HERE (*({ const CAS Params* q_ = kp; asm volatile("" : "+s"(q_)); q_; }))
    unsigned char* ws = p.ws;
    volatile LAS unsigned* misc = (volatile LAS unsigned*)(lds + 131072);
    if (threadIdx.x < 8) misc[threadIdx.x] = 0u;
    __syncthreads();
    XcdBarrier bar = xcd_barrier_post((unsigned*)ws, misc);
    const int lo = p.ph_lo, hi = p.ph_hi;
#ifndef PH_MASK
#define PH_MASK 0xff
#endif
#define IN(k) (((PH_MASK >> (k)) & 1) && lo <= (k) && (k) < hi)
#define SEAM(k) do { if (IN(k) && IN((k) + 1)) xcd_barrier(bar); } while (0)
#define REPEAT(k) _Pragma("nounroll") for (int rep_ = 0; rep_ < ((((REP_MASK) >> (k)) & 1) ? 2 : 1); ++rep_, (rep_ < ((((REP_MASK) >> (k)) & 1) ? 2 : 1) ? xcd_barrier(bar) : (void)0))
    if ((REP_MASK >> 12) & 1) { xcd_barrier(bar); xcd_barrier(bar); xcd_barrier(bar); xcd_barrier(bar); }
    if (IN(0)) REPEAT(0) phase0(P_HERE, lds, G);
    SEAM(0);
    if (IN(1)) REPEAT(1) {
        pg8::Gemm g{(const bf16_t*)(ws + WS_XB) + (size_t)16 * D, (const bf16_t*)(ws + WS_WIN), MP / 256, DIN / 256, D, (size_t)256 * D * 2, (size_t)128 * D * 2};
        pg8::StaticOrder S; S.init(g.nM, g.nN, G, (int)blockIdx.x, D / 64, 1);
        LAS float* rstab1 = (LAS float*)(lds + 131072 + 1024);
        rstd1_table((const float*)(ws + WS_RS1), rstab1, S); __syncthreads();
        PRef q = P_HERE; EpiZ E{rstab1, (bf16_t*)(ws + WS_Z), q.out};
        pg8::gemm_phase<EpiZ, false, true, true>(lds, g, S, E, nullptr, nullptr);
        if ((int)blockIdx.x >= P1_TAIL_WG0 && G == 256) convert_items(P_HERE, lds, ((int)blockIdx.x - P1_TAIL_WG0) * 8 + (opaque_tid() >> 6), (G - P1_TAIL_WG0) * 8, IT_O, IT_S1);
        else if (G != 256) convert_items(P_HERE, lds, (int)blockIdx.x * 8 + (opaque_tid() >> 6), G * 8, IT_O, IT_S3);
    }
    SEAM(1);
    if (IN(2)) REPEAT(2) mixer_phase<1>(P_HERE, lds, G);
    SEAM(2);
    if (IN(3)) REPEAT(3) mixer_phase<2>(P_HERE, lds, G);
    SEAM(3);
    if (IN(4)) REPEAT(4) {
        pg8::Gemm g{(const bf16_t*)(ws + WS_YM), (const bf16_t*)(ws + WS_WO), MP / 256, D / 256, DMIX, (size_t)256 * DMIX * 2, (size_t)128 * DMIX * 2};
        pg8::StaticOrder S; S.init(g.nM, g.nN, G, (int)blockIdx.x, DMIX / 64, P4_SPLIT);
        EpiX1 E{(bf16_t*)(ws + WS_XB) + (size_t)16 * D, (float*)(ws + WS_SSQ)};
        pg8::gemm_phase<EpiX1, false, true, true>(lds, g, S, E, (float*)(ws + WS_Z), (unsigned*)ws + CW_TK4 + rep_ * 128 * 64);
        if ((int)blockIdx.x >= P4_TAIL_WG0 && G == 256) convert_items(P_HERE, lds, ((int)blockIdx.x - P4_TAIL_WG0) * 8 + (opaque_tid() >> 6), (G - P4_TAIL_WG0) * 8, IT_S3, IT_G);
        else if (G != 256) convert_items(P_HERE, lds, (int)blockIdx.x * 8 + (opaque_tid() >> 6), G * 8, IT_S3, IT_G);
    }
    SEAM(4);
    if (IN(5)) REPEAT(5) {
        pg8::Gemm g{(const bf16_t*)(ws + WS_XB) + (size_t)14 * D, (const bf16_t*)(ws + WS_WUP), 37, 2 * DFF / 256, D, (size_t)252 * D * 2, (size_t)64 * D * 2};
        pg8::StaticOrder S; S.init(g.nM, g.nN, G, (int)blockIdx.x, D / 64, 1);
        LAS float* rstab = (LAS float*)(lds + 131072 + 1024); LAS float* wtab = rstab + 8 * 256;
        PRef q = P_HERE; ffn_rstd_table((const float*)(ws + WS_SSQ), q.conv_f_w, q.conv_f_b, rstab, wtab, S); __syncthreads();
        EpiFFN E{q.st_fc, (bf16_t*)(ws + WS_Z), q.out, rstab, wtab};
        pg8::gemm_phase<EpiFFN, true, true, true>(lds, g, S, E, nullptr, nullptr);
    }
    SEAM(5);
    if (IN(6)) {
        pg8::Gemm g{(const bf16_t*)(ws + WS_Z), (const bf16_t*)(ws + WS_WDN), MP / 256, D / 256, DFF, (size_t)256 * DFF * 2, (size_t)128 * DFF * 2};
        pg8::StaticOrder S; S.init(g.nM, g.nN, G, (int)blockIdx.x, DFF / 64, P6_SPLIT);
        EpiOut E{(const bf16_t*)(ws + WS_XB) + (size_t)16 * D, (bf16_t*)(ws + WS_YM)};
        pg8::gemm_phase<EpiOut, false, true, true>(lds, g, S, E, (float*)(ws + WS_WIN), (unsigned*)ws + CW_TK6);
    }
    SEAM(6);
    if (IN(7)) REPEAT(7) final_phase(P_HERE, G);
#undef IN
#undef SEAM
}

extern "C" void kernel_launch(void* const* d_in, const int* in_sizes, int n_in, void* d_out, int out_size, void* d_ws, size_t ws_size, hipStream_t stream) {
    static int grid = 0;
    if (grid == 0) {
        if (n_in != 26 || (size_t)out_size != O_END || ws_size < WS_END) { fprintf(stderr, "kernel_launch: unexpected problem (n_in %d, out %d, ws %zu; need ws >= %zu)\n", n_in, out_size, ws_size, (size_t)WS_END); grid = -1; return; }
        int dev = 0, cus = 0, per_cu = 0;
        hipGetDevice(&dev); hipDeviceGetAttribute(&cus, hipDeviceAttributeMultiprocessorCount, dev);
        if (hipFuncSetAttribute((const void*)hymba_fwd, hipFuncAttributeMaxDynamicSharedMemorySize, LDS_BYTES) != hipSuccess) { fprintf(stderr, "kernel_launch: hipFuncSetAttribute failed\n"); grid = -1; return; }
        if (hipOccupancyMaxActiveBlocksPerMultiprocessor(&per_cu, (const void*)hymba_fwd, 512, LDS_BYTES) != hipSuccess || per_cu < 1) { fprintf(stderr, "kernel_launch: occupancy query says %d\n", per_cu); grid = -1; return; }
        if (cus < GRID) { fprintf(stderr, "kernel_launch: built for a %d-CU device, found %d CUs\n", GRID, cus); grid = -1; return; }
        grid = GRID;
    }
    if (grid < 0) return;
    Params p{};
    const float** f = (const float**)&p;
    for (int i = 0; i < 26; ++i) f[i] = (const float*)d_in[i];
    p.out = (float*)d_out; p.ws = (unsigned char*)d_ws;
    if (hipMemsetAsync(d_ws, 0, CTL_WORDS * 4, stream) != hipSuccess) { fprintf(stderr, "kernel_launch: memset failed\n"); return; }
    if (MK_N_LAUNCHES == 1) {
        p.ph_lo = 0; p.ph_hi = N_PHASES;
        hipLaunchKernelGGL(hymba_fwd, dim3(grid), dim3(512), LDS_BYTES, stream, p);
    } else {
        for (int k = 0; k < N_PHASES; ++k) { p.ph_lo = k; p.ph_hi = k + 1; hipLaunchKernelGGL(hymba_fwd, dim3(grid), dim3(512), LDS_BYTES, stream, p); }
    }
}
```

Before: 1.008 ms.

## Tile B weights per K-block, run split slices first, replace grid barriers with flags

The B weight operand is now read in a K-blocked layout (BM×BK tiles laid out contiguously), so each staged load is one contiguous chunk. The phase-4 split-K units run first and reduce through per-tile tickets. The grid seam between the two mixer passes is removed in favour of per-head LRU completion counters. Several other changes ride along: per-table setup is overlapped with the first GEMM loads, the FFN tile order is remapped, idle workgroups get conversion work, the final phase uses a dynamic chunk queue, and the cross-XCD barrier is simplified. Together these aim to cut barrier stalls and load imbalance, at the cost of added spin-wait synchronisation and a dependence on the weight re-layout being done elsewhere.

After: 961.8 us. -4.5%, faster.

```diff
diff --git a/kernel.hip b/kernel.hip
--- a/kernel.hip
+++ b/kernel.hip
@@ -26,8 +26,11 @@
                  O_PSC = O_PRC + NB * 3 * DA, O_PFC = O_PSC + NB * 2 * DB, O_SH = O_PFC + NB * 2 * DFF, O_SRC = O_SH + NS * DA,
                  O_SSC = O_SRC + (size_t)NS * 3 * DA, O_SFC = O_SSC + (size_t)NS * 2 * DB, O_END = O_SFC + (size_t)NS * 2 * DFF;
 constexpr size_t MiB = 1u << 20;
-constexpr int CW_TK6 = 4096, CTL_WORDS = 4096 + 256 * 64;
+constexpr int CW_QB = 4096 + 256 * 64;
+constexpr int CW_TK6 = 4096, CTL_WORDS = 4096 + 256 * 64 + 8 * 64;
 constexpr int P6_SPLIT = 6, P4_SPLIT = 4, CW_TK4 = CW_TK6 + 64 * 64;
+constexpr int CW_Q0 = 3904, CW_Q7 = 3968;
+constexpr int CW_LRU_DONE = 3520;
 constexpr int GRID = 256;
 constexpr size_t WS_WIN = 1 * MiB;
 constexpr size_t WS_WO = WS_WIN + (size_t)DIN * D * 2;
@@ -108,18 +111,33 @@
 struct Unit { int pm, pn, kb, nk, piece, lu, idx; };
 struct Gemm { const bf16_t* A; const bf16_t* Bt; int nM, nN, K; size_t a_tstep, a_hstep; };
 struct StaticOrder {
-    int nM, nN, nwg, G, c, nt, split, nfull, nleft, limit = 1 << 20, first = 0;
-    __device__ __forceinline__ void init(int nM_, int nN_, int G_, int c_, int nt_, int split_) { nM = nM_; nN = nN_; nwg = nM * nN; G = G_; c = c_; nt = nt_; nfull = (nwg / G) * G; nleft = nwg - nfull;
+    int nM, nN, nwg, G, c, nt, split, nfull, nleft, limit = 1 << 20, first = 0; bool sf = false, ffn = false;
+    __device__ __forceinline__ void init(int nM_, int nN_, int G_, int c_, int nt_, int split_, bool sf_ = false) { sf = sf_; nM = nM_; nN = nN_; nwg = nM * nN; G = G_; c = c_; nt = nt_; nfull = (nwg / G) * G; nleft = nwg - nfull;
         split = (split_ > 1 && nleft > 0 && nleft * split_ <= G && (nt / split_) * split_ == nt && ((nt / split_) & 1) == 0) ? split_ : 1; }
+    __device__ __forceinline__ void map2(int L, int nwg_, int nM_, Unit& u) const {
+        int wgid = L; { const int q = nwg_ / NXCD, r = nwg_ % NXCD, xcd = wgid % NXCD, off = wgid / NXCD; wgid = (xcd < r ? xcd * (q + 1) : r * (q + 1) + (xcd - r) * q) + off; }
+        const int nig = WGM * nN, gid = wgid / nig, rem = wgid - gid * nig, fm = gid * WGM, glast = nM_ % WGM;
+        if (nM_ - fm >= WGM || glast == 0) { u.pm = fm + (rem & (WGM - 1)); u.pn = rem / WGM; }
+        else { u.pm = fm + rem % glast; u.pn = rem / glast; }
+    }
     __device__ __forceinline__ void map(int L, Unit& u) const {
-        int wgid = L; { const int q = nwg / NXCD, r = nwg % NXCD, xcd = wgid % NXCD, off = wgid / NXCD; wgid = (xcd < r ? xcd * (q + 1) : r * (q + 1) + (xcd - r) * q) + off; }
-        const int nig = WGM * nN, gid = wgid / nig, rem = wgid - gid * nig, fm = gid * WGM, glast = nM % WGM;
-        if (nM - fm >= WGM || glast == 0) { u.pm = fm + (rem & (WGM - 1)); u.pn = rem / WGM; }
-        else { u.pm = fm + rem % glast; u.pn = rem / glast; }
+        if (!ffn) { map2(L, nwg, nM, u); return; }
+        constexpr int NPLAIN = 28 * 48;
+        if (L < NPLAIN) { map2(L, NPLAIN, 28, u); u.pm = u.pm + 1 + u.pm / 7; }
+        else { const int lu = L - NPLAIN, ps = lu / 48; u.pn = lu - ps * 48; u.pm = ps < 4 ? 8 * ps : 28 + ps; }
     }
     __device__ __forceinline__ bool next(int i, Unit& u) const {
         u.kb = 0; u.nk = nt; u.piece = -1; u.lu = 0; u.idx = i;
         i += first; if (i >= limit) return false;
+        if (sf) {
+            if (split > 1 && c < nleft * split) {
+                if (i == 0) { u.lu = c % nleft; u.piece = c / nleft; u.nk = nt / split; u.kb = u.piece * u.nk; map(nfull + u.lu, u); return true; }
+                --i;
+            }
+            const long L = (long)i * G + c;
+            if (L >= (split > 1 ? nfull : nwg)) return false;
+            map((int)L, u); return true;
+        }
         const long L = (long)i * G + c;
         if (L < nfull || split == 1) { if (L >= nwg) return false; map((int)L, u); return true; }
         if (L >= nfull + G || c >= nleft * split) return false;
@@ -142,18 +160,19 @@
         acc[A][b][Mi][0] = s0; acc[A][b][Mi][1] = s1;
     }
 }
-template <class Epi, bool FFNMAP, bool ALIGN_EPI, bool SP2>
-__device__ __forceinline__ void gemm_phase(LAS unsigned char* lds, const Gemm g, const StaticOrder& S, const Epi& E, float* slabs, unsigned* tickets, bool dry = false) {
+struct NoPre { __device__ __forceinline__ void operator()() const {} };
+template <class Epi, bool FFNMAP, bool ALIGN_EPI, bool SP2, class Pre = NoPre>
+__device__ __forceinline__ void gemm_phase(LAS unsigned char* lds, const Gemm g, const StaticOrder& S, const Epi& E, float* slabs, unsigned* tickets, bool dry = false, const Pre& pre = Pre()) {
     int tid = threadIdx.x; asm volatile("" : "+v"(tid));
     const int wid = __builtin_amdgcn_readfirstlane(tid >> 6), lane = tid & 63, wr = wid >> 2, wc = wid & 3, fr = lane & 15, fq = lane >> 4;
     const int K = g.K;
     unsigned voffA[2], voffB[2];
 #pragma unroll
     for (int i = 0; i < 2; ++i) { int R, C; stage_rc(tid * 16 + i * 8192, R, C); const int Ra = FFNMAP ? (126 * (R >> 6) + 4 * (R & 15) + ((R >> 4) & 3)) : R;
-        voffA[i] = (unsigned)(Ra * K + C) * 2u; voffB[i] = (unsigned)(R * K + C) * 2u; }
-    const size_t kstep = (size_t)(BK * 2);
+        voffA[i] = (unsigned)(Ra * K + C) * 2u; voffB[i] = (unsigned)(R * BK + C) * 2u; }
+    const size_t kstep = (size_t)(BK * 2), kstepB = (size_t)BM * BK * 2;
     const size_t hstepA = g.a_hstep, tstepA = g.a_tstep;
-    const size_t hstepB = (size_t)HALF * K * 2, tstepB = 2 * hstepB;
+    const size_t hstepB = (size_t)HALF * BK * 2, tstepB = (size_t)(K / BK) * kstepB;
     const unsigned ldsw = (unsigned)wid * 1024u;
     const int aoff = lds_byte(wr * 64 + fr, fq * 8), boff = lds_byte(wc * 32 + fr, fq * 8);
 #define PG8_SA(b, h) (((b) * 2 + (h)) * HTB)
@@ -168,7 +187,8 @@
 #define PG8_WAIT_L(n) asm volatile("s_waitcnt lgkmcnt(" #n ")" ::: "memory")
 #define PG8_BAR __builtin_amdgcn_s_barrier()
 #define PG8_SCHED __builtin_amdgcn_sched_barrier(0)
-    Unit cur, nxt; int ui = 0;
+    Unit cur, nxt, sl; int ui = 0; bool signalled = false;
+    sl.piece = -1; sl.lu = 0; sl.pm = 0; sl.pn = 0; sl.kb = 0; sl.nk = 0; sl.idx = 0;
     if (!S.next(0, cur)) return;
     f32x4 acc[2][2][4][2];
 #pragma unroll
@@ -180,29 +200,30 @@
 #pragma unroll
                 for (int n = 0; n < 2; ++n) acc[a][b][m][n] = (f32x4){0.f, 0.f, 0.f, 0.f};
     bf16x8 At[4][2], B0[2][2], B1[2][2];
-    const char* cA = (const char*)g.A + (size_t)cur.pm * tstepA + (size_t)cur.kb * kstep; const char* cB = (const char*)g.Bt + (size_t)cur.pn * tstepB + (size_t)cur.kb * kstep;
+    const char* cA = (const char*)g.A + (size_t)cur.pm * tstepA + (size_t)cur.kb * kstep; const char* cB = (const char*)g.Bt + (size_t)cur.pn * tstepB + (size_t)cur.kb * kstepB;
     if constexpr (SP2) {
         PG8_STAGE(PG8_SB(0, 0), cB, voffB); PG8_STAGE(PG8_SB(0, 1), cB + hstepB, voffB); PG8_STAGE(PG8_SA(0, 0), cA, voffA); PG8_STAGE(PG8_SA(0, 1), cA + hstepA, voffA);
+        pre();
         if (wr == 1) PG8_BAR;
         PG8_WAIT_V(2); PG8_BAR;
-        PG8_STAGE(PG8_SB(1, 0), cB + kstep, voffB); PG8_STAGE(PG8_SA(1, 0), cA + kstep, voffA); PG8_STAGE(PG8_SB(1, 1), cB + hstepB + kstep, voffB);
+        PG8_STAGE(PG8_SB(1, 0), cB + kstepB, voffB); PG8_STAGE(PG8_SA(1, 0), cA + kstep, voffA); PG8_STAGE(PG8_SB(1, 1), cB + hstepB + kstepB, voffB);
         PG8_WAIT_V(6); PG8_BAR;
     } else {
         PG8_STAGE(PG8_SB(0, 0), cB, voffB); PG8_STAGE(PG8_SA(0, 0), cA, voffA); PG8_STAGE(PG8_SB(0, 1), cB + hstepB, voffB); PG8_STAGE(PG8_SA(0, 1), cA + hstepA, voffA);
         if (wr == 1) PG8_BAR;
         PG8_WAIT_V(4); PG8_BAR;
-        PG8_STAGE(PG8_SB(1, 0), cB + kstep, voffB); PG8_STAGE(PG8_SA(1, 0), cA + kstep, voffA); PG8_STAGE(PG8_SB(1, 1), cB + hstepB + kstep, voffB);
+        PG8_STAGE(PG8_SB(1, 0), cB + kstepB, voffB); PG8_STAGE(PG8_SA(1, 0), cA + kstep, voffA); PG8_STAGE(PG8_SB(1, 1), cB + hstepB + kstepB, voffB);
         PG8_WAIT_V(6); PG8_BAR;
     }
     for (;;) {
         const bool has_next = S.next(ui + 1, nxt);
-        const char* nA = has_next ? (const char*)g.A + (size_t)nxt.pm * tstepA + (size_t)nxt.kb * kstep : cA; const char* nB = has_next ? (const char*)g.Bt + (size_t)nxt.pn * tstepB + (size_t)nxt.kb * kstep : cB;
+        const char* nA = has_next ? (const char*)g.A + (size_t)nxt.pm * tstepA + (size_t)nxt.kb * kstep : cA; const char* nB = has_next ? (const char*)g.Bt + (size_t)nxt.pn * tstepB + (size_t)nxt.kb * kstepB : cB;
         const int nt = cur.nk;
         for (int t = 0; t < nt; t += 2) {
             const bool last = (t == nt - 2);
             const char* a1 = cA + (size_t)(t + 1) * kstep;
-            const char* a2 = last ? nA : cA + (size_t)(t + 2) * kstep; const char* b2 = last ? nB : cB + (size_t)(t + 2) * kstep;
-            const char* a3 = a2 + kstep; const char* b3 = b2 + kstep;
+            const char* a2 = last ? nA : cA + (size_t)(t + 2) * kstep; const char* b2 = last ? nB : cB + (size_t)(t + 2) * kstepB;
+            const char* a3 = a2 + kstep; const char* b3 = b2 + kstepB;
             if constexpr (SP2) {
             PG8_LDB(B0, 0, 0); PG8_LDB(B1, 0, 1); PG8_SCHED; PG8_LDA(At, 0, 0); PG8_STAGE(PG8_SA(1, 1), a1 + hstepA, voffA);
             PG8_WAIT_V(8); PG8_WAIT_L(0); PG8_BAR; PG8_MMA(0, 0, At, B0); PG8_MMA(0, 1, At, B1); PG8_BAR; PG8_SCHED;
@@ -232,7 +253,29 @@
             }
         }
         if constexpr (ALIGN_EPI) { if (wr == 0) PG8_BAR; }
-        if (cur.piece < 0 && !dry) E(acc, cur, wr, wc, fr, fq);
+        if constexpr (Epi::SPLIT && Epi::SLICE_FIRST) {
+            if (cur.piece >= 0) {
+                if (!dry) {
+                    const __amdgpu_buffer_rsrc_t rs = __builtin_amdgcn_make_buffer_rsrc((void*)((unsigned char*)slabs + (size_t)cur.lu * (8 * SLAB_SLOTS * 16384)), (short)0, 8 * SLAB_SLOTS * 16384, 0x00020000);
+#pragma unroll
+                    for (int a = 0; a < 2; ++a)
+#pragma unroll
+                        for (int m = 0; m < 4; ++m)
+#pragma unroll
+                            for (int b = 0; b < 2; ++b) { const f32x4 v0 = acc[a][b][m][0], v1 = acc[a][b][m][1];
+                                u32x4 w; w.x = cvt_pk_bf16(v0[0], v0[1]); w.y = cvt_pk_bf16(v0[2], v0[3]); w.z = cvt_pk_bf16(v1[0], v1[1]); w.w = cvt_pk_bf16(v1[2], v1[3]);
+                                __builtin_amdgcn_raw_buffer_store_b128(w, rs, ((a * 4 + m) * SLAB_SLOTS + cur.piece) * 16384 + b * 8192 + tid * 16, 0, 16); }
+                }
+                sl = cur;
+            } else {
+                if (!has_next && sl.piece >= 0) {
+                    PG8_WAIT_V(0); PG8_BAR;
+                    if (tid == 0) __hip_atomic_fetch_add(tickets + 64 * sl.lu, 1u, __ATOMIC_RELAXED, __HIP_MEMORY_SCOPE_AGENT);
+                    signalled = true;
+                }
+                if (!dry) E(acc, cur, wr, wc, fr, fq);
+            }
+        } else { if (cur.piece < 0 && !dry) E(acc, cur, wr, wc, fr, fq); }
         if (!has_next) break;
 #pragma unroll
         for (int a = 0; a < 2; ++a)
@@ -248,7 +291,7 @@
     PG8_WAIT_V(0);
     if constexpr (!ALIGN_EPI) { if (wr == 0) PG8_BAR; }
     PG8_BAR;
-    if constexpr (Epi::SPLIT) {
+    if constexpr (Epi::SPLIT && !Epi::SLICE_FIRST) {
     if (cur.piece >= 0 && !dry) {
         unsigned char* slab0 = (unsigned char*)slabs + (size_t)cur.lu * (8 * SLAB_SLOTS * 16384);
         {
@@ -286,6 +329,43 @@
                 default: reduce_rowgroup<3, 1, 2>(acc, slab0, tid, nsl); reduce_rowgroup<3, 1, 3>(acc, slab0, tid, nsl); break;
             }
             E(acc, cur, wr, wc, fr, fq, 3u << (2 * cur.piece));
+        }
+    }
+    }
+    if constexpr (Epi::SPLIT && Epi::SLICE_FIRST) {
+    if (sl.piece >= 0 && !dry) {
+        const unsigned char* slab0 = (const unsigned char*)slabs + (size_t)sl.lu * (8 * SLAB_SLOTS * 16384);
+        const int nsl = S.split;
+        if (tid == 0) {
+            if (!signalled) __hip_atomic_fetch_add(tickets + 64 * sl.lu, 1u, __ATOMIC_RELAXED, __HIP_MEMORY_SCOPE_AGENT);
+            if (sl.piece < 4) {
+                unsigned sp = 0;
+                while (__hip_atomic_load(tickets + 64 * sl.lu, __ATOMIC_RELAXED, __HIP_MEMORY_SCOPE_AGENT) < (unsigned)nsl) { __builtin_amdgcn_s_sleep(2); if (++sp > (1u << 20)) break; }
+                __builtin_amdgcn_fence(__ATOMIC_ACQUIRE, "agent"); asm volatile("s_waitcnt vmcnt(0)" ::: "memory");
+            }
+        }
+        __syncthreads();
+        if (sl.piece < 4) {
+            constexpr int NSL = Epi::NSL;
+            const int A = sl.piece >> 1, Mi0 = (sl.piece & 1) * 2;
+            const unsigned char* sp = slab0 + (size_t)((A * 4 + Mi0) * SLAB_SLOTS) * 16384 + tid * 16;
+            u32x4 pv[2][2][NSL];
+#pragma unroll
+            for (int mi = 0; mi < 2; ++mi)
+#pragma unroll
+                for (int b = 0; b < 2; ++b)
+#pragma unroll
+                    for (int src = 0; src < NSL; ++src) pv[mi][b][src] = *(const u32x4*)(sp + (size_t)(mi * SLAB_SLOTS + src) * 16384 + b * 8192);
+#pragma unroll
+            for (int mi = 0; mi < 2; ++mi)
+#pragma unroll
+                for (int b = 0; b < 2; ++b) {
+                    f32x4 s0 = (f32x4){0.f, 0.f, 0.f, 0.f}, s1 = s0;
+#pragma unroll
+                    for (int src = 0; src < NSL; ++src) { float f[8]; unpack8(pv[mi][b][src], f); s0 += (f32x4){f[0], f[1], f[2], f[3]}; s1 += (f32x4){f[4], f[5], f[6], f[7]}; }
+                    acc[0][b][mi][0] = s0; acc[0][b][mi][1] = s1;
+                }
+            E(acc, sl, wr, wc, fr, fq, 0x3u, A * 128 + Mi0 * 16);
         }
     }
     }
@@ -305,7 +385,7 @@
 typedef f32x4 Acc[2][2][4][2];
 
 struct EpiZ {
-    static constexpr bool SPLIT = false;
+    static constexpr bool SPLIT = false, SLICE_FIRST = false;
     const LAS float* rstab; bf16_t* z; float* out;
     __device__ __forceinline__ void operator()(const Acc& acc, const pg8::Unit& u, int wr, int wc, int fr, int fq) const {
         asm volatile("" : "+v"(fr), "+v"(fq));
@@ -337,9 +417,9 @@
     for (int i = tid >> 8; S.next(i, u); i += 2) { const int r = u.pm * 256 + q; tab[i * 256 + q] = r < M ? rstd1[r] : 0.f; }
 }
 struct EpiX1 {
-    static constexpr bool SPLIT = true;
+    static constexpr bool SPLIT = true, SLICE_FIRST = true; static constexpr int NSL = P4_SPLIT;
     bf16_t* xb; float* ssq;
-    __device__ __forceinline__ void operator()(const Acc& acc, const pg8::Unit& u, int wr, int wc, int fr, int fq, unsigned gmask = 0xffu) const {
+    __device__ __forceinline__ void operator()(const Acc& acc, const pg8::Unit& u, int wr, int wc, int fr, int fq, unsigned gmask = 0xffu, int rowoff = 0) const {
         asm volatile("" : "+v"(fr), "+v"(fq));
         const int col0 = u.pn * 256 + wc * 32 + 8 * fq;
 #pragma unroll
@@ -348,7 +428,7 @@
             u32x4 xv[4][2];
 #pragma unroll
             for (int m = 0; m < 4; ++m) {
-                const int r = u.pm * 256 + ai * 128 + wr * 64 + m * 16 + fr;
+                const int r = u.pm * 256 + rowoff + ai * 128 + wr * 64 + m * 16 + fr;
                 const bf16_t* xr = xb + (size_t)(r < M ? r : 0) * D + col0;
 #pragma unroll
                 for (int bj = 0; bj < 2; ++bj) xv[m][bj] = *(const u32x4*)(xr + bj * 128);
@@ -356,7 +436,7 @@
 #pragma unroll
             for (int m = 0; m < 4; ++m) {
                 if (!((gmask >> (ai * 4 + m)) & 1u)) continue;
-                const int r = u.pm * 256 + ai * 128 + wr * 64 + m * 16 + fr;
+                const int r = u.pm * 256 + rowoff + ai * 128 + wr * 64 + m * 16 + fr;
                 const bool valid = r < M;
                 float ss = 0.f;
 #pragma unroll
@@ -375,26 +455,31 @@
     }
 };
 struct EpiOut {
-    static constexpr bool SPLIT = true;
+    static constexpr bool SPLIT = true, SLICE_FIRST = false; static constexpr int NSL = P6_SPLIT;
     const bf16_t* x1b; bf16_t* x2b;
-    __device__ __forceinline__ void operator()(const Acc& acc, const pg8::Unit& u, int wr, int wc, int fr, int fq, unsigned gmask = 0xffu) const {
+    __device__ __forceinline__ void operator()(const Acc& acc, const pg8::Unit& u, int wr, int wc, int fr, int fq, unsigned gmask = 0xffu, int rowoff = 0) const {
         asm volatile("" : "+v"(fr), "+v"(fq));
         const int col0 = u.pn * 256 + wc * 32 + 8 * fq;
+        u32x4 xva[2][4][2];
 #pragma unroll
         for (int ai = 0; ai < 2; ++ai) {
             if (!((gmask >> (ai * 4)) & 0xfu)) continue;
-            u32x4 xv[4][2];
 #pragma unroll
             for (int m = 0; m < 4; ++m) {
-                const int r = u.pm * 256 + ai * 128 + wr * 64 + m * 16 + fr;
+                const int r = u.pm * 256 + rowoff + ai * 128 + wr * 64 + m * 16 + fr;
                 const bf16_t* xr = x1b + (size_t)(r < M ? r : 0) * D + col0;
 #pragma unroll
-                for (int bj = 0; bj < 2; ++bj) xv[m][bj] = *(const u32x4*)(xr + bj * 128);
-            }
+                for (int bj = 0; bj < 2; ++bj) xva[ai][m][bj] = *(const u32x4*)(xr + bj * 128);
+            }
+        }
+#pragma unroll
+        for (int ai = 0; ai < 2; ++ai) {
+            if (!((gmask >> (ai * 4)) & 0xfu)) continue;
+            u32x4 (&xv)[4][2] = xva[ai];
 #pragma unroll
             for (int m = 0; m < 4; ++m) {
                 if (!((gmask >> (ai * 4 + m)) & 1u)) continue;
-                const int r = u.pm * 256 + ai * 128 + wr * 64 + m * 16 + fr;
+                const int r = u.pm * 256 + rowoff + ai * 128 + wr * 64 + m * 16 + fr;
                 if (r < M) {
 #pragma unroll
                     for (int bj = 0; bj < 2; ++bj) {
@@ -409,7 +494,7 @@
     }
 };
 struct EpiFFN {
-    static constexpr bool SPLIT = false;
+    static constexpr bool SPLIT = false, SLICE_FIRST = false;
     const float* st_fc; bf16_t* hid; float* out; const LAS float* rstab; const LAS float* wtab;
     template <bool PLAIN>
     __device__ __forceinline__ void body(Acc& acc, const pg8::Unit& u, int wr, int wc, int fr, int fq, int gbase, int f0,
@@ -441,7 +526,7 @@
                         if (t == 0) { p1a = s1a; p1b = s1b; p2a = s0a; p2b = s0b; } else { p2a = s1a; p2b = s1b; }
                     }
                 }
-                const f32x4 ga = wv[0][0] * p2a + wv[1][0] * p1a + wv[2][0] * c0 + wv[3][0], gb = wv[0][1] * p2b + wv[1][1] * p1b + wv[2][1] * c1 + wv[3][1];
+                const f32x4 ga = wv[0][0] * p2a + (wv[1][0] * p1a + (wv[2][0] * c0 + wv[3][0])), gb = wv[0][1] * p2b + (wv[1][1] * p1b + (wv[2][1] * c1 + wv[3][1]));
                 const f32x4 va = acc[ai][1][m][0], vb = acc[ai][1][m][1];
                 if (valid) {
                     u32x4 w;
@@ -498,8 +583,19 @@
     }
 }
 
+struct ChunkQueue {
+    unsigned* head; volatile LAS int* slot; int nchunks; unsigned nxt;
+    __device__ __forceinline__ void start(int tid) { if (tid == 0) nxt = __hip_atomic_fetch_add(head, 1u, __ATOMIC_RELAXED, __HIP_MEMORY_SCOPE_AGENT); }
+    __device__ __forceinline__ int pull(int tid) {
+        __syncthreads();
+        if (tid == 0) { slot[0] = (int)nxt; if ((int)nxt < nchunks) nxt = __hip_atomic_fetch_add(head, 1u, __ATOMIC_RELAXED, __HIP_MEMORY_SCOPE_AGENT); }
+        __syncthreads();
+        const int q = slot[0];
+        return q < nchunks ? q : -1;
+    }
+};
 __device__ __forceinline__ int invperm32(int q) { return 16 * ((q >> 2) & 1) + 4 * (q >> 3) + (q & 3); }
-__device__ __forceinline__ void p0_transpose_item(const float* W, int K, int N, const float* kscale, bf16_t* WT, int mode, LAS float* scr, int item, int lane) {
+__device__ __forceinline__ void p0_transpose_item(const float* W, int K, int N, const float* kscale, bf16_t* WT, int mode, LAS float* scr, int item, int lane, bool tiled) {
     const int nblk = N / 32, kb = item / nblk, nb = item % nblk, k0 = 64 * kb, n0 = 32 * nb;
     float v[32];
     const float* src = W + (size_t)(k0 + (lane >> 5)) * N + n0 + (lane & 31);
@@ -517,7 +613,9 @@
     for (int j = 0; j < 4; ++j) { const int n = (lane >> 3) + 8 * j; const LAS float* sp = scr + (8 * c) * 33 + n;
         u32x4 o; o.x = cvt_pk_bf16(sp[0 * 33] * ks0[0], sp[1 * 33] * ks0[1]); o.y = cvt_pk_bf16(sp[2 * 33] * ks0[2], sp[3 * 33] * ks0[3]);
         o.z = cvt_pk_bf16(sp[4 * 33] * ks1[0], sp[5 * 33] * ks1[1]); o.w = cvt_pk_bf16(sp[6 * 33] * ks1[2], sp[7 * 33] * ks1[3]);
-        *(u32x4*)(WT + (size_t)(rbase + (mode == 2 ? n : invperm32(n))) * K + k0 + 8 * c) = o; }
+        const int row = rbase + (mode == 2 ? n : invperm32(n));
+        const size_t off = tiled ? (((size_t)(row >> 8) * (K / 64) + kb) * 256 + (row & 255)) * 64 + 8 * c : (size_t)row * K + k0 + 8 * c;
+        *(u32x4*)(WT + off) = o; }
     asm volatile("s_waitcnt lgkmcnt(0)" ::: "memory");
 }
 constexpr int I_IN = (D / 64) * (DIN / 32), I_O = (DMIX / 64) * (D / 32), I_UP = (D / 64) * (2 * DFF / 32), I_DN = (DFF / 64) * (D / 32), I_G = 2 * NH * 8;
@@ -528,23 +626,31 @@
     LAS float* scr = (LAS float*)(lds + wave * 16384);
     for (int it = lo + rank; it < hi; it += nwaves) {
         int r = it;
-        if (r < I_IN) { p0_transpose_item(p.w_in, D, DIN, p.g_mix, (bf16_t*)(ws + WS_WIN), 0, scr, r, lane); continue; } r -= I_IN;
-        if (r < I_O) { p0_transpose_item(p.w_o, DMIX, D, nullptr, (bf16_t*)(ws + WS_WO), 0, scr, r, lane); continue; } r -= I_O;
-        if (r < I_UP) { p0_transpose_item(p.w_up, D, 2 * DFF, p.g_ffn, (bf16_t*)(ws + WS_WUP), 1, scr, r, lane); continue; } r -= I_UP;
-        if (r < I_DN) { p0_transpose_item(p.w_down, DFF, D, nullptr, (bf16_t*)(ws + WS_WDN), 0, scr, r, lane); continue; } r -= I_DN;
+        if (r < I_IN) { p0_transpose_item(p.w_in, D, DIN, p.g_mix, (bf16_t*)(ws + WS_WIN), 0, scr, r, lane, true); continue; } r -= I_IN;
+        if (r < I_O) { p0_transpose_item(p.w_o, DMIX, D, nullptr, (bf16_t*)(ws + WS_WO), 0, scr, r, lane, true); continue; } r -= I_O;
+        if (r < I_UP) { p0_transpose_item(p.w_up, D, 2 * DFF, p.g_ffn, (bf16_t*)(ws + WS_WUP), 1, scr, r, lane, true); continue; } r -= I_UP;
+        if (r < I_DN) { p0_transpose_item(p.w_down, DFF, D, nullptr, (bf16_t*)(ws + WS_WDN), 0, scr, r, lane, true); continue; } r -= I_DN;
         { const int mat = r >> 3, sub = r & 7, gsel = mat / NH, n = mat % NH;
-          p0_transpose_item((gsel ? p.w_gate_x : p.w_gate_a) + (size_t)n * 128 * 128, 128, 128, nullptr, (bf16_t*)(ws + WS_WG) + (size_t)mat * 128 * 128, 0, scr, sub, lane); }
-    }
-}
-constexpr int P1_TAIL_WG0 = (888 % 256), P4_TAIL_WG0 = (296 % 256) * P4_SPLIT, IT_S1 = IT_O + 10600, IT_S2 = IT_S1 + 300, IT_S3 = IT_S2 + 2400;
+          p0_transpose_item((gsel ? p.w_gate_x : p.w_gate_a) + (size_t)n * 128 * 128, 128, 128, nullptr, (bf16_t*)(ws + WS_WG) + (size_t)mat * 128 * 128, 0, scr, sub, lane, false); }
+    }
+}
+constexpr int P1_TAIL_WG0 = (888 % 256), P4_TAIL_WG0 = (296 % 256) * P4_SPLIT, IT_S1 = IT_O + 12000, IT_S2 = IT_S1 + 300, IT_S3 = IT_S2 + 3400, IT_S4 = IT_G - 2000, P5_IDLE_WG0 = (37 * 48) % 256;
 __device__ __forceinline__ void phase0(PRef p, LAS unsigned char* lds, int G) {
     const int tid = opaque_tid(), lane = tid & 63, wave = tid >> 6;
     unsigned char* ws = p.ws;
     const int gw = blockIdx.x * 8 + wave, NGW = G * 8;
-    convert_items(p, lds, gw, NGW, 0, IT_O);
-    convert_items(p, lds, gw, NGW, IT_G, IT_END);
+    constexpr int P0_CSTATIC = 2 * GRID * 8, P0_CCH = (IT_O - P0_CSTATIC) / 8, P0_GCH = (IT_END - IT_G) / 8;
+    static_assert(P0_CSTATIC + 8 * P0_CCH == IT_O && 8 * P0_GCH == IT_END - IT_G, "P0 conversion chunks");
+    convert_items(p, lds, gw, NGW, 0, P0_CSTATIC);
     { bf16_t* xb = (bf16_t*)(ws + WS_XB) + (size_t)16 * D; float* rstd1 = (float*)(ws + WS_RS1);
-      for (int m = gw; m < M; m += NGW) {
+      constexpr int P0_STATIC = 2 * GRID * 8, P0_NCH = (M - P0_STATIC) / 8;
+      static_assert(P0_STATIC + 8 * P0_NCH == M, "P0 tail chunks");
+      ChunkQueue Q{(unsigned*)ws + CW_Q0, (volatile LAS int*)(lds + 131072 + 64), P0_CCH + P0_GCH + P0_NCH, 0u};
+      Q.start(tid);
+      int m = gw, k_ = 0;
+      for (;;) {
+          if (m < 0) break;
+          {
           const f32x4* xr = (const f32x4*)x_row_ptr(p.x_prompt, p.x_sample, p.meta, m) + lane;
           f32x4 v[8]; float s = 0.f;
 #pragma unroll
@@ -554,13 +660,31 @@
           u32x2* o = (u32x2*)(xb + (size_t)m * D) + lane;
 #pragma unroll
           for (int j = 0; j < 8; ++j) { u32x2 w; w.x = cvt_pk_bf16(v[j][0], v[j][1]); w.y = cvt_pk_bf16(v[j][2], v[j][3]); o[64 * j] = w; }
+          }
+          if (++k_ < 2) m += NGW;
+          else {
+              int q;
+              while ((q = Q.pull(tid)) >= 0 && q < P0_CCH + P0_GCH) {
+                  const int it = q < P0_CCH ? P0_CSTATIC + 8 * q + wave : IT_G + 8 * (q - P0_CCH) + wave;
+                  convert_items(p, lds, 0, 1, it, it + 1);
+              }
+              m = q < 0 ? -1 : P0_STATIC + 8 * (q - P0_CCH - P0_GCH) + wave;
+          }
       } }
 }
 
 __device__ __forceinline__ void branch_b(PRef p, int G) {
     const bf16_t* z = (const bf16_t*)(p.ws + WS_Z); bf16_t* ym = (bf16_t*)(p.ws + WS_YM);
-    const int total = (M / 4) * 128;
-    for (int idx = blockIdx.x * 512 + opaque_tid(); idx < total; idx += G * 512) {
+    constexpr int total = (M / 4) * 128, NCHUNK = total / 64, PER_HEAD = NCHUNK / 8;
+    static_assert(PER_HEAD * 8 * 64 == total, "branch_b chunks");
+    const int lane_ = opaque_tid() & 63, qh_ = (int)blockIdx.x & 7;
+    unsigned* head_ = (unsigned*)p.ws + CW_QB + 64 * qh_;
+    unsigned nxt_ = 0; if (lane_ == 0) nxt_ = __hip_atomic_fetch_add(head_, 1u, __ATOMIC_RELAXED, __HIP_MEMORY_SCOPE_AGENT);
+    for (;;) {
+        const int cur_ = __builtin_amdgcn_readfirstlane((int)nxt_);
+        if (cur_ >= PER_HEAD) break;
+        if (lane_ == 0) nxt_ = __hip_atomic_fetch_add(head_, 1u, __ATOMIC_RELAXED, __HIP_MEMORY_SCOPE_AGENT);
+        const int idx = (qh_ * PER_HEAD + cur_) * 64 + lane_;
         const int m0 = (idx >> 7) * 4, g = idx & 127, ch = 8 * g;
         int is_s, seq, t0; row_decode(m0, is_s, seq, t0);
         u32x4 rc[6], rv[6], rg[4];
@@ -848,14 +972,19 @@
         }
     }
     if constexpr (PASS == 1 && !IS_S) {
+        const __amdgpu_buffer_rsrc_t trs = __builtin_amdgcn_make_buffer_rsrc((void*)tot, (short)0, (int)((size_t)NB * NCH * DA * 2 * 4), 0x00020000);
         if (fr == 0) {
-            float* tp = tot + ((size_t)(b * LRU_NSEG + seg) * 2) * DA + gch;
+            const unsigned tb = (unsigned)((((size_t)(b * LRU_NSEG + seg) * 2) * DA + gch) * 4);
 #pragma unroll
             for (int ks = 0; ks < 4; ++ks) {
-                *(f32x4*)(tp + 32 * ks) = (f32x4){Pt[ks][0], Pt[ks][1], Pt[ks][2], Pt[ks][3]}; *(f32x4*)(tp + 32 * ks + 4) = (f32x4){Pt[ks][4], Pt[ks][5], Pt[ks][6], Pt[ks][7]};
-                *(f32x4*)(tp + DA + 32 * ks) = (f32x4){hin[ks][0], hin[ks][1], hin[ks][2], hin[ks][3]}; *(f32x4*)(tp + DA + 32 * ks + 4) = (f32x4){hin[ks][4], hin[ks][5], hin[ks][6], hin[ks][7]};
-            }
-        }
+                __builtin_amdgcn_raw_buffer_store_b128(__builtin_bit_cast(u32x4, (f32x4){Pt[ks][0], Pt[ks][1], Pt[ks][2], Pt[ks][3]}), trs, tb + (32 * ks) * 4, 0, 16);
+                __builtin_amdgcn_raw_buffer_store_b128(__builtin_bit_cast(u32x4, (f32x4){Pt[ks][4], Pt[ks][5], Pt[ks][6], Pt[ks][7]}), trs, tb + (32 * ks + 4) * 4, 0, 16);
+                __builtin_amdgcn_raw_buffer_store_b128(__builtin_bit_cast(u32x4, (f32x4){hin[ks][0], hin[ks][1], hin[ks][2], hin[ks][3]}), trs, tb + (DA + 32 * ks) * 4, 0, 16);
+                __builtin_amdgcn_raw_buffer_store_b128(__builtin_bit_cast(u32x4, (f32x4){hin[ks][4], hin[ks][5], hin[ks][6], hin[ks][7]}), trs, tb + (DA + 32 * ks + 4) * 4, 0, 16);
+            }
+        }
+        asm volatile("s_waitcnt vmcnt(0)" ::: "memory");
+        if (lane == 0) __hip_atomic_fetch_add((unsigned*)p.ws + CW_LRU_DONE + 8 * (4 * n + b), 1u, __ATOMIC_RELAXED, __HIP_MEMORY_SCOPE_AGENT);
     }
 }
 
@@ -946,6 +1075,16 @@
     const int v = blockIdx.x, n = v / LRU_WG_PER_HEAD, jg = v % LRU_WG_PER_HEAD;
     const bool lru_wg = v < NH * LRU_WG_PER_HEAD && (PASS == 1 || jg < LRU_IDLE_J0);
     if (lru_wg) {
+        if constexpr (PASS == 2) {
+            if (tid == 0) {
+                const int w0 = jg * 8, w1 = (w0 + 7 < LRU_PITEMS - 1) ? w0 + 7 : LRU_PITEMS - 1;
+                for (int bb = w0 / LRU_NSEG; bb <= w1 / LRU_NSEG; ++bb) {
+                    unsigned sp = 0;
+                    while (__hip_atomic_load((unsigned*)p.ws + CW_LRU_DONE + 8 * (4 * n + bb), __ATOMIC_RELAXED, __HIP_MEMORY_SCOPE_AGENT) < (unsigned)LRU_NSEG) { __builtin_amdgcn_s_sleep(2); if (++sp > (1u << 22)) break; }
+                }
+                __builtin_amdgcn_fence(__ATOMIC_ACQUIRE, "agent"); asm volatile("s_waitcnt vmcnt(0)" ::: "memory");
+            }
+        }
         __syncthreads();
         if (!(PASS == 2 && G == GRID && p.ph_lo <= 2))
         {
@@ -964,6 +1103,7 @@
         if (wi < LRU_PITEMS) { if constexpr (PASS == 1) lru_wave_item<1, false>(p, lds, n, wi / LRU_NSEG, wi % LRU_NSEG); else lru_finish_item(p, lds, n, wi / LRU_NSEG, wi % LRU_NSEG); }
         else if (PASS == 1 && wi < LRU_PITEMS + LRU_SITEMS) lru_wave_item<2, true>(p, lds, n, wi - LRU_PITEMS, 0);
     } else if (G == GRID) {
+        __syncthreads();
         constexpr int NIDLE1 = GRID - NH * LRU_WG_PER_HEAD, PER_HEAD = LRU_WG_PER_HEAD - LRU_IDLE_J0, NIDLE2 = NIDLE1 + NH * PER_HEAD;
         const int idx = v >= NH * LRU_WG_PER_HEAD ? v - NH * LRU_WG_PER_HEAD : NIDLE1 + n * PER_HEAD + (jg - LRU_IDLE_J0);
         convert_items(p, lds, idx * 8 + wave, (PASS == 1 ? NIDLE1 : NIDLE2) * 8, PASS == 1 ? IT_S1 : IT_S2, PASS == 1 ? IT_S2 : IT_S3);
@@ -971,13 +1111,20 @@
     if (PASS == 1) { branch_b(p, G); if ((REP_MASK >> 11) & 1) branch_b(p, G); }
 }
 
-__device__ __forceinline__ void final_phase(PRef p, int G) {
+__device__ __forceinline__ void final_phase(PRef p, int G, LAS unsigned char* lds) {
     const int tid_ = opaque_tid(), lane = tid_ & 63, gw = blockIdx.x * 8 + (tid_ >> 6), NGW = G * 8;
     const bf16_t* x2b = (const bf16_t*)(p.ws + WS_YM);
     f32x4 gf[8];
 #pragma unroll
     for (int j = 0; j < 8; ++j) gf[j] = ((const f32x4*)p.g_final)[lane + 64 * j];
-    for (int o = gw; o < NB * SEQ + MSR; o += NGW) {
+    constexpr int P7_ROWS = NB * SEQ + MSR, P7_STATIC = 2 * GRID * 8, P7_NCH = (P7_ROWS - P7_STATIC) / 8;
+    static_assert(P7_STATIC + 8 * P7_NCH == P7_ROWS, "P7 tail chunks");
+    ChunkQueue Q{(unsigned*)p.ws + CW_Q7, (volatile LAS int*)lds, P7_NCH, 0u};
+    Q.start(tid_);
+    int o = gw, k_ = 0;
+    for (;;) {
+        if (o < 0) break;
+        {
         const int r = o < NB * SEQ ? (o / SEQ) * TP + NMETA + (o % SEQ) : MPR + (o - NB * SEQ);
         const u32x2* xr = (const u32x2*)(x2b + (size_t)r * D) + lane;
         f32x4 v[8]; float s = 0.f;
@@ -989,6 +1136,9 @@
         f32x4* yo = (f32x4*)(p.out + (size_t)o * D) + lane;
 #pragma unroll
         for (int j = 0; j < 8; ++j) __builtin_nontemporal_store(v[j] * rs * gf[j], yo + 64 * j);
+        }
+        if (++k_ < 2) o += NGW;
+        else { const int q = Q.pull(tid_); o = q < 0 ? -1 : P7_STATIC + 8 * q + (tid_ >> 6); }
     }
 }
 
@@ -1042,10 +1192,9 @@
             if (og + 1u == (tg + 1u) * nx) xb_add(&bar[XB_TOPGEN], 1u);
             else XB_SPIN(xb_ld(&bar[XB_TOPGEN]) == tg, bar);
             __builtin_amdgcn_fence(__ATOMIC_ACQUIRE, "agent");
-            xb_add(&bar[XB_XGEN(b.x)], 1u);
             asm volatile("s_waitcnt vmcnt(0)" ::: "memory");
         } else {
-            XB_SPIN(xb_ld(&bar[XB_XGEN(b.x)]) == gen, bar);
+            XB_SPIN(xb_ld(&bar[XB_TOPGEN]) == gen, bar);
             __builtin_amdgcn_fence(__ATOMIC_ACQUIRE, "agent");
             asm volatile("s_waitcnt vmcnt(0)" ::: "memory");
         }
@@ -1081,33 +1230,34 @@
         pg8::Gemm g{(const bf16_t*)(ws + WS_XB) + (size_t)16 * D, (const bf16_t*)(ws + WS_WIN), MP / 256, DIN / 256, D, (size_t)256 * D * 2, (size_t)128 * D * 2};
         pg8::StaticOrder S; S.init(g.nM, g.nN, G, (int)blockIdx.x, D / 64, 1);
         LAS float* rstab1 = (LAS float*)(lds + 131072 + 1024);
-        rstd1_table((const float*)(ws + WS_RS1), rstab1, S); __syncthreads();
         PRef q = P_HERE; EpiZ E{rstab1, (bf16_t*)(ws + WS_Z), q.out};
-        pg8::gemm_phase<EpiZ, false, true, true>(lds, g, S, E, nullptr, nullptr);
+        auto pre1 = [&]() { rstd1_table((const float*)(ws + WS_RS1), rstab1, S); __syncthreads(); };
+        pg8::gemm_phase<EpiZ, false, true, true>(lds, g, S, E, nullptr, nullptr, false, pre1);
         if ((int)blockIdx.x >= P1_TAIL_WG0 && G == 256) convert_items(P_HERE, lds, ((int)blockIdx.x - P1_TAIL_WG0) * 8 + (opaque_tid() >> 6), (G - P1_TAIL_WG0) * 8, IT_O, IT_S1);
         else if (G != 256) convert_items(P_HERE, lds, (int)blockIdx.x * 8 + (opaque_tid() >> 6), G * 8, IT_O, IT_S3);
     }
     SEAM(1);
-    if (IN(2)) REPEAT(2) mixer_phase<1>(P_HERE, lds, G);
-    SEAM(2);
-    if (IN(3)) REPEAT(3) mixer_phase<2>(P_HERE, lds, G);
+    if (IN(2)) mixer_phase<1>(P_HERE, lds, G);
+    if (IN(3)) mixer_phase<2>(P_HERE, lds, G);
     SEAM(3);
     if (IN(4)) REPEAT(4) {
         pg8::Gemm g{(const bf16_t*)(ws + WS_YM), (const bf16_t*)(ws + WS_WO), MP / 256, D / 256, DMIX, (size_t)256 * DMIX * 2, (size_t)128 * DMIX * 2};
-        pg8::StaticOrder S; S.init(g.nM, g.nN, G, (int)blockIdx.x, DMIX / 64, P4_SPLIT);
+        pg8::StaticOrder S; S.init(g.nM, g.nN, G, (int)blockIdx.x, DMIX / 64, P4_SPLIT, true);
         EpiX1 E{(bf16_t*)(ws + WS_XB) + (size_t)16 * D, (float*)(ws + WS_SSQ)};
         pg8::gemm_phase<EpiX1, false, true, true>(lds, g, S, E, (float*)(ws + WS_Z), (unsigned*)ws + CW_TK4 + rep_ * 128 * 64);
-        if ((int)blockIdx.x >= P4_TAIL_WG0 && G == 256) convert_items(P_HERE, lds, ((int)blockIdx.x - P4_TAIL_WG0) * 8 + (opaque_tid() >> 6), (G - P4_TAIL_WG0) * 8, IT_S3, IT_G);
+        if ((int)blockIdx.x >= P4_TAIL_WG0 && G == 256) convert_items(P_HERE, lds, ((int)blockIdx.x - P4_TAIL_WG0) * 8 + (opaque_tid() >> 6), (G - P4_TAIL_WG0) * 8, IT_S3, IT_S4);
         else if (G != 256) convert_items(P_HERE, lds, (int)blockIdx.x * 8 + (opaque_tid() >> 6), G * 8, IT_S3, IT_G);
     }
     SEAM(4);
     if (IN(5)) REPEAT(5) {
         pg8::Gemm g{(const bf16_t*)(ws + WS_XB) + (size_t)14 * D, (const bf16_t*)(ws + WS_WUP), 37, 2 * DFF / 256, D, (size_t)252 * D * 2, (size_t)64 * D * 2};
-        pg8::StaticOrder S; S.init(g.nM, g.nN, G, (int)blockIdx.x, D / 64, 1);
+        pg8::StaticOrder S; S.init(g.nM, g.nN, G, (int)blockIdx.x, D / 64, 1); S.ffn = true;
         LAS float* rstab = (LAS float*)(lds + 131072 + 1024); LAS float* wtab = rstab + 8 * 256;
-        PRef q = P_HERE; ffn_rstd_table((const float*)(ws + WS_SSQ), q.conv_f_w, q.conv_f_b, rstab, wtab, S); __syncthreads();
+        PRef q = P_HERE;
         EpiFFN E{q.st_fc, (bf16_t*)(ws + WS_Z), q.out, rstab, wtab};
-        pg8::gemm_phase<EpiFFN, true, true, true>(lds, g, S, E, nullptr, nullptr);
+        auto pre5 = [&]() { ffn_rstd_table((const float*)(ws + WS_SSQ), q.conv_f_w, q.conv_f_b, rstab, wtab, S); __syncthreads(); };
+        pg8::gemm_phase<EpiFFN, true, true, true>(lds, g, S, E, nullptr, nullptr, false, pre5);
+        if ((int)blockIdx.x >= P5_IDLE_WG0 && G == 256) convert_items(P_HERE, lds, ((int)blockIdx.x - P5_IDLE_WG0) * 8 + (opaque_tid() >> 6), (G - P5_IDLE_WG0) * 8, IT_S4, IT_G);
     }
     SEAM(5);
     if (IN(6)) {
@@ -1117,7 +1267,7 @@
         pg8::gemm_phase<EpiOut, false, true, true>(lds, g, S, E, (float*)(ws + WS_WIN), (unsigned*)ws + CW_TK6);
     }
     SEAM(6);
-    if (IN(7)) REPEAT(7) final_phase(P_HERE, G);
+    if (IN(7)) final_phase(P_HERE, G, lds);
 #undef IN
 #undef SEAM
 }
```
